# Kernel optimization log

Measured on AMD Instinct MI355X. Metric: run time of the kernel, lower is better.

## Reference

```python
"""Hybrid interleaved decoder trunk: 4 post-norm (DeepNorm) residual layers.

Layer i uses token mixer (i mod 2):
  0 -> gated DeltaNet (short causal conv on q/k/v, per-head decay, chunked delta rule)
  1 -> differential attention (two causal softmax maps per head, learned lambda, rotary)
Every token mixer is followed by a gated ConvFFN (causal depthwise conv, width 3).
x <- LayerNorm(alpha * x + sublayer(x)), alpha = (2*DEPTH)^(1/4).

Inputs:  x (BATCH, SEQ, D_MODEL) float32, positions (BATCH, SEQ) int32, per-layer weights.
Output:  (BATCH, SEQ, D_MODEL).
"""
import math
import jax, jax.numpy as jnp
from jax import lax

D_MODEL = 1024
BATCH = 32
SEQ = 2048
DEPTH = 4

N_MIXERS = 2
N_GDN_LAYERS = (DEPTH + 1) // 2
N_DIFF_LAYERS = DEPTH // 2

GDN_HEADS = 8
GDN_DK = 128
GDN_DV = 128
GDN_QK = GDN_HEADS * GDN_DK
GDN_V = GDN_HEADS * GDN_DV
GDN_CONV = 4
GDN_CHUNK = 64
GDN_IN = 2 * GDN_QK + 2 * GDN_V + 2 * GDN_HEADS

DIFF_HEADS = 8
DIFF_HD = D_MODEL // (2 * DIFF_HEADS)
DIFF_IN = 3 * D_MODEL
DIFF_Q_BLOCK = 128
ROPE_THETA = 10000.0

FFN_HIDDEN = 2816
FFN_CONV = 3

DEEPNORM_ALPHA = (2.0 * DEPTH) ** 0.25
DEEPNORM_BETA = (8.0 * DEPTH) ** -0.25
LN_EPS = 1e-5
RMS_EPS = 1e-6


def layer_norm(x, g, b):
    xf = x.astype(jnp.float32)
    mu = jnp.mean(xf, -1, keepdims=True)
    var = jnp.mean(jnp.square(xf - mu), -1, keepdims=True)
    return ((xf - mu) * lax.rsqrt(var + LN_EPS)).astype(x.dtype) * g + b


def rms_norm(x, w):
    xf = x.astype(jnp.float32)
    return (xf * lax.rsqrt(jnp.mean(xf * xf, -1, keepdims=True) + RMS_EPS)).astype(x.dtype) * w


def l2_norm(x):
    xf = x.astype(jnp.float32)
    return xf * lax.rsqrt(jnp.sum(xf * xf, -1, keepdims=True) + RMS_EPS)


def causal_dwconv(x, w):
    """Causal depthwise conv over positions. x [B,T,C], w [K,C]; y_t = sum_j w[j] x_{t-K+1+j}."""
    K = w.shape[0]
    T = x.shape[1]
    xp = jnp.pad(x, ((0, 0), (K - 1, 0), (0, 0)))
    y = xp[:, K - 1:K - 1 + T] * w[K - 1]
    for j in range(K - 1):
        y = y + xp[:, j:j + T] * w[j]
    return y


def rope_tables(positions, head_dim):
    inv_freq = ROPE_THETA ** (-jnp.arange(0, head_dim, 2, dtype=jnp.float32) / head_dim)
    ang = positions.astype(jnp.float32)[..., None] * inv_freq
    return jnp.cos(ang)[:, :, None, None, :], jnp.sin(ang)[:, :, None, None, :]


def apply_rope(x, cos, sin):
    """Rotate-half rotary on the last axis. x [B,T,H,2,hd], cos/sin [B,T,1,1,hd/2]."""
    xf = x.astype(jnp.float32)
    x1, x2 = jnp.split(xf, 2, -1)
    return jnp.concatenate([x1 * cos - x2 * sin, x2 * cos + x1 * sin], -1).astype(x.dtype)


def gated_delta_rule_chunked(q, k, v, g, beta):
    """S_t = exp(g_t) (I - b_t k_t k_t^T) S_{t-1} + b_t k_t v_t^T,  o_t = S_t^T q_t / sqrt(dk).
    q,k [B,T,H,dk] (unit norm), v [B,T,H,dv], g [B,T,H] (log decay <= 0), beta [B,T,H]."""
    f32 = jnp.float32
    B, T, H, dk = q.shape
    dv = v.shape[-1]
    C = GDN_CHUNK
    N = T // C

    def to_chunks(t):
        t = t.astype(f32).reshape((B, N, C, H) + t.shape[3:])
        return jnp.moveaxis(t, (1, 3), (0, 2))

    q = to_chunks(q) * (dk ** -0.5)
    k = to_chunks(k)
    v = to_chunks(v)
    beta = to_chunks(beta)
    gc = jnp.cumsum(to_chunks(g), axis=-1)
    causal = jnp.tril(jnp.ones((C, C), bool))
    strict = jnp.tril(jnp.ones((C, C), bool), -1)
    decay = jnp.exp(jnp.where(causal, gc[..., :, None] - gc[..., None, :], -jnp.inf))

    kb = k * beta[..., None]
    low = jnp.where(strict, jnp.einsum('nbhid,nbhjd->nbhij', kb, k) * decay, 0.0)
    a_mat = low + jnp.eye(C, dtype=f32)
    rhs = jnp.concatenate([v * beta[..., None], kb * jnp.exp(gc)[..., None]], -1)
    sol = lax.linalg.triangular_solve(a_mat, rhs, left_side=True, lower=True, unit_diagonal=True)
    u, w = sol[..., :dv], sol[..., dv:]

    attn_intra = jnp.where(causal, jnp.einsum('nbhid,nbhjd->nbhij', q, k) * decay, 0.0)
    q_dec = q * jnp.exp(gc)[..., None]
    g_last = gc[..., -1]
    k_dec = k * jnp.exp(g_last[..., None] - gc)[..., None]

    def step(S, xs):
        q_i, k_i, u_i, w_i, a_i, gl = xs
        v_new = u_i - jnp.einsum('bhcd,bhde->bhce', w_i, S)
        o = jnp.einsum('bhcd,bhde->bhce', q_i, S) + jnp.einsum('bhij,bhje->bhie', a_i, v_new)
        S = S * jnp.exp(gl)[..., None, None] + jnp.einsum('bhcd,bhce->bhde', k_i, v_new)
        return S, o

    S0 = jnp.zeros((B, H, dk, dv), f32)
    _, o = lax.scan(step, S0, (q_dec, k_dec, u, w, attn_intra, g_last))
    return jnp.moveaxis(o, (0, 2), (1, 3)).reshape(B, T, H, dv)


def gated_deltanet(x, w_in, conv_w, a_log, dt_bias, norm_w, w_out):
    B, T, _ = x.shape
    h = x @ w_in
    s0 = 2 * GDN_QK + GDN_V
    qkv, gate, a, b = jnp.split(h, [s0, s0 + GDN_V, s0 + GDN_V + GDN_HEADS], axis=-1)
    qkv = jax.nn.silu(causal_dwconv(qkv, conv_w))
    q, k, v = jnp.split(qkv, [GDN_QK, 2 * GDN_QK], axis=-1)
    q = l2_norm(q.reshape(B, T, GDN_HEADS, GDN_DK))
    k = l2_norm(k.reshape(B, T, GDN_HEADS, GDN_DK))
    v = v.reshape(B, T, GDN_HEADS, GDN_DV)
    beta = jax.nn.sigmoid(b.astype(jnp.float32))
    g = -jnp.exp(a_log.astype(jnp.float32)) * jax.nn.softplus(a.astype(jnp.float32) + dt_bias.astype(jnp.float32))
    o = gated_delta_rule_chunked(q, k, v, g, beta).astype(x.dtype)
    o = rms_norm(o, norm_w) * jax.nn.silu(gate.reshape(B, T, GDN_HEADS, GDN_DV))
    return o.reshape(B, T, GDN_V) @ w_out


def diff_attention(x, cos, sin, w_in, lam_q1, lam_k1, lam_q2, lam_k2, subln_w, w_out, lambda_init):
    B, T, _ = x.shape
    q, k, v = jnp.split(x @ w_in, 3, axis=-1)
    q = apply_rope(q.reshape(B, T, DIFF_HEADS, 2, DIFF_HD), cos, sin)
    k = apply_rope(k.reshape(B, T, DIFF_HEADS, 2, DIFF_HD), cos, sin)
    v = v.reshape(B, T, DIFF_HEADS, 2 * DIFF_HD)
    f32 = jnp.float32
    lam = (jnp.exp(jnp.sum(lam_q1.astype(f32) * lam_k1.astype(f32)))
           - jnp.exp(jnp.sum(lam_q2.astype(f32) * lam_k2.astype(f32))) + lambda_init)
    nb = T // DIFF_Q_BLOCK
    q_blocks = jnp.moveaxis(q.reshape(B, nb, DIFF_Q_BLOCK, DIFF_HEADS, 2, DIFF_HD), 1, 0)
    kpos = jnp.arange(T)
    scale = DIFF_HD ** -0.5

    def block(args):
        q_blk, i = args
        s = jnp.einsum('bqhcd,bkhcd->bhcqk', q_blk, k, preferred_element_type=f32) * scale
        qpos = i * DIFF_Q_BLOCK + jnp.arange(DIFF_Q_BLOCK)
        s = jnp.where(kpos[None, :] <= qpos[:, None], s, -jnp.inf)
        p = jax.nn.softmax(s, axis=-1)
        p = p[:, :, 0] - lam * p[:, :, 1]
        return jnp.einsum('bhqk,bkhe->bqhe', p.astype(v.dtype), v)

    o = lax.map(block, (q_blocks, jnp.arange(nb)))
    o = jnp.moveaxis(o, 0, 1).reshape(B, T, DIFF_HEADS, 2 * DIFF_HD)
    o = rms_norm(o, subln_w) * (1.0 - lambda_init)
    return o.reshape(B, T, D_MODEL) @ w_out


def conv_ffn(x, w_up, conv_w, conv_b, w_down):
    h = causal_dwconv(x @ w_up, conv_w) + conv_b
    a, b = jnp.split(h, 2, axis=-1)
    return (jax.nn.silu(a) * b) @ w_down


def setup_inputs(seed: int = 0) -> dict:
    key = jax.random.key(seed)
    ks = jax.random.split(key, 24)
    f32 = jnp.float32
    nrm = lambda k, shape, s: jax.random.normal(k, shape, f32) * s
    x = jax.random.normal(ks[0], (BATCH, SEQ, D_MODEL), f32)
    offset = jax.random.randint(ks[1], (BATCH, 1), 0, 4096, dtype=jnp.int32)
    positions = offset + jnp.arange(SEQ, dtype=jnp.int32)[None, :]
    ng, nd = N_GDN_LAYERS, N_DIFF_LAYERS
    conv_ch = 2 * GDN_QK + GDN_V
    dt = jnp.exp(jax.random.uniform(ks[2], (ng, GDN_HEADS), f32, math.log(1e-3), math.log(1e-1)))
    return {
        "x": x,
        "positions": positions,
        "gdn_w_in": nrm(ks[3], (ng, D_MODEL, GDN_IN), D_MODEL ** -0.5),
        "gdn_conv_w": nrm(ks[4], (ng, GDN_CONV, conv_ch), GDN_CONV ** -0.5),
        "gdn_a_log": jnp.log(jax.random.uniform(ks[5], (ng, GDN_HEADS), f32, 1.0, 16.0)),
        "gdn_dt_bias": dt + jnp.log(-jnp.expm1(-dt)),
        "gdn_norm_w": 1.0 + nrm(ks[6], (ng, GDN_DV), 0.02),
        "gdn_w_out": nrm(ks[7], (ng, GDN_V, D_MODEL), GDN_V ** -0.5 * DEEPNORM_BETA),
        "diff_w_in": nrm(ks[8], (nd, D_MODEL, DIFF_IN), D_MODEL ** -0.5),
        "diff_lam_q1": nrm(ks[9], (nd, DIFF_HD), 0.1),
        "diff_lam_k1": nrm(ks[10], (nd, DIFF_HD), 0.1),
        "diff_lam_q2": nrm(ks[11], (nd, DIFF_HD), 0.1),
        "diff_lam_k2": nrm(ks[12], (nd, DIFF_HD), 0.1),
        "diff_subln_w": 1.0 + nrm(ks[13], (nd, 2 * DIFF_HD), 0.02),
        "diff_w_out": nrm(ks[14], (nd, D_MODEL, D_MODEL), D_MODEL ** -0.5 * DEEPNORM_BETA),
        "ffn_w_up": nrm(ks[15], (DEPTH, D_MODEL, 2 * FFN_HIDDEN), D_MODEL ** -0.5),
        "ffn_conv_w": nrm(ks[16], (DEPTH, FFN_CONV, 2 * FFN_HIDDEN), FFN_CONV ** -0.5),
        "ffn_conv_b": nrm(ks[17], (DEPTH, 2 * FFN_HIDDEN), 0.01),
        "ffn_w_down": nrm(ks[18], (DEPTH, FFN_HIDDEN, D_MODEL), FFN_HIDDEN ** -0.5 * DEEPNORM_BETA),
        "ln_mix_g": 1.0 + nrm(ks[19], (DEPTH, D_MODEL), 0.02),
        "ln_mix_b": nrm(ks[20], (DEPTH, D_MODEL), 0.01),
        "ln_ffn_g": 1.0 + nrm(ks[21], (DEPTH, D_MODEL), 0.02),
        "ln_ffn_b": nrm(ks[22], (DEPTH, D_MODEL), 0.01),
    }


def reference(x, positions, gdn_w_in, gdn_conv_w, gdn_a_log, gdn_dt_bias, gdn_norm_w, gdn_w_out,
              diff_w_in, diff_lam_q1, diff_lam_k1, diff_lam_q2, diff_lam_k2, diff_subln_w, diff_w_out,
              ffn_w_up, ffn_conv_w, ffn_conv_b, ffn_w_down, ln_mix_g, ln_mix_b, ln_ffn_g, ln_ffn_b):
    cos, sin = rope_tables(positions, DIFF_HD)
    for i in range(DEPTH):
        j = i // N_MIXERS
        if i % N_MIXERS == 0:
            m = gated_deltanet(x, gdn_w_in[j], gdn_conv_w[j], gdn_a_log[j], gdn_dt_bias[j],
                               gdn_norm_w[j], gdn_w_out[j])
        else:
            lambda_init = 0.8 - 0.6 * math.exp(-0.3 * i)
            m = diff_attention(x, cos, sin, diff_w_in[j], diff_lam_q1[j], diff_lam_k1[j],
                               diff_lam_q2[j], diff_lam_k2[j], diff_subln_w[j], diff_w_out[j],
                               lambda_init)
        x = layer_norm(DEEPNORM_ALPHA * x + m, ln_mix_g[i], ln_mix_b[i])
        f = conv_ffn(x, ffn_w_up[i], ffn_conv_w[i], ffn_conv_b[i], ffn_w_down[i])
        x = layer_norm(DEEPNORM_ALPHA * x + f, ln_ffn_g[i], ln_ffn_b[i])
    return x
```

## Files before the change

### kernel.hip

```cpp
#include <hip/hip_runtime.h>
#include <hip/hip_cooperative_groups.h>
#include <cstdio>
#include <cstdint>
namespace cg = cooperative_groups;
#ifndef PROBE_REP
#define PROBE_REP 0
#endif
#define REPS(k) for (int rep_ = 0; rep_ < ((PROBE_REP) == (k) ? 2 : 1); ++rep_)
namespace pg8 {
#define PG8_LAS __attribute__((address_space(3)))
typedef unsigned short bf16_t;
typedef short bf16x8 __attribute__((ext_vector_type(8)));
typedef float f32x4 __attribute__((ext_vector_type(4)));
typedef unsigned u32x4 __attribute__((ext_vector_type(4)));
constexpr int BM = 256, BK = 64, HALF = 128, HTB = HALF * BK * 2  , STAGE_BYTES = 8 * HTB, NXCD = 8, WGM = 8;

__host__ __device__ __forceinline__ int lds_byte(int r, int c) { const int st = (r >> 4) * 2 + (c >> 5), rr = r & 15, cc = c & 31, ob = rr * 64 + cc * 2; return st * 1024 + (ob ^ (((ob >> 9) & 1) << 5)); }
__host__ __device__ __forceinline__ void stage_rc(int b, int& R, int& C) { const int st = b / 1024, sb = b % 1024, swz = sb ^ (((sb >> 9) & 1) << 5); R = (st >> 1) * 16 + swz / 64; C = (st & 1) * 32 + (swz % 64) / 2; }
__host__ __device__ __forceinline__ int perm32(int rho) { const int n = rho >> 4, i = rho & 15; return 8 * (i >> 2) + 4 * n + (i & 3); }

struct Unit { int pm, pn; };
struct Gemm { const bf16_t* A; const bf16_t* Bt; int M, N, K, lda; };

struct StaticOrder {
    int nM, nN, nwg, G, c;
    __host__ __device__ void init(int M, int N, int G_, int c_) { nM = M / BM; nN = N / BM; nwg = nM * nN; G = G_; c = c_; }
    __host__ __device__ bool next(int i, Unit& u) const {
        const long L = (long)i * G + c; if (L >= nwg) return false;
        int wgid = (int)L; { const int q = nwg / NXCD, r = nwg % NXCD, xcd = wgid % NXCD, off = wgid / NXCD; wgid = (xcd < r ? xcd * (q + 1) : r * (q + 1) + (xcd - r) * q) + off; }
        const int nig = WGM * nN, gid = wgid / nig, fm = gid * WGM, gsz = (nM - fm) < WGM ? (nM - fm) : WGM;
        u.pm = fm + ((wgid % nig) % gsz); u.pn = (wgid % nig) / gsz; return true;
    }
    __device__ __forceinline__ void a_ready(const Unit&) const {}
    __device__ __forceinline__ void done(const Unit&) const {}
};
typedef float f32x2 __attribute__((ext_vector_type(2)));
typedef __bf16 bf16x2v __attribute__((ext_vector_type(2)));
__device__ __forceinline__ unsigned cvt_pk_bf16(float lo, float hi) { f32x2 v = {lo, hi}; bf16x2v b = __builtin_convertvector(v, bf16x2v); return __builtin_bit_cast(unsigned, b); }

struct EpiBf16 {
    static constexpr bool PERM = true, AFTER_DRAIN = false;
    bf16_t* O; int ldc;
    __device__ __forceinline__ void operator()(const f32x4 (&acc)[2][2][4][2], const Unit& u, int wr, int wc, int fr, int fq) const {
        const int row0 = u.pm * BM + wr * 64 + fr; const int col0 = u.pn * BM + wc * 32 + 8 * fq;
#pragma unroll
        for (int ai = 0; ai < 2; ++ai)
#pragma unroll
            for (int m = 0; m < 4; ++m) { bf16_t* rowp = O + (size_t)(row0 + ai * HALF + m * 16) * ldc + col0;
#pragma unroll
                for (int bj = 0; bj < 2; ++bj) { const f32x4 v0 = acc[ai][bj][m][0], v1 = acc[ai][bj][m][1];
                    u32x4 w; w.x = cvt_pk_bf16(v0[0], v0[1]); w.y = cvt_pk_bf16(v0[2], v0[3]); w.z = cvt_pk_bf16(v1[0], v1[1]); w.w = cvt_pk_bf16(v1[2], v1[3]);
                    *(u32x4*)(rowp + bj * HALF) = w; } }
    }
};
struct EpiResid {
    static constexpr bool PERM = false, AFTER_DRAIN = false;
    const float* base; float* out; int ldc; float alpha;
    __device__ __forceinline__ void operator()(const f32x4 (&acc)[2][2][4][2], const Unit& u, int wr, int wc, int fr, int fq) const {
        const int col0 = u.pn * BM + wc * 32 + 4 * fq;
#pragma unroll
        for (int ai = 0; ai < 2; ++ai)
#pragma unroll
            for (int m = 0; m < 4; ++m) { const int r = ai * HALF + wr * 64 + m * 16 + fr; const size_t off = (size_t)(u.pm * BM + r) * ldc + col0;
#pragma unroll
                for (int bj = 0; bj < 2; ++bj)
#pragma unroll
                    for (int n = 0; n < 2; ++n) { const f32x4 bs = *(const f32x4*)(base + off + bj * HALF + n * 16); const f32x4 o = bs * alpha + acc[ai][bj][m][n];
                        *(f32x4*)(out + off + bj * HALF + n * 16) = o; }
                asm volatile("" ::: "memory"); }
    }
};

template <class Epi, class Sched, bool ALIGN_EPI, bool SP2, int KC, int LDAC>
__device__ __forceinline__ void gemm_phase(PG8_LAS unsigned char* lds, const Gemm g, const Sched& S, const Epi& E) {
    int tid_ = threadIdx.x; asm volatile("" : "+v"(tid_));
    const int tid = tid_, wid = __builtin_amdgcn_readfirstlane(tid >> 6), lane = tid & 63, wr = wid >> 2, wc = wid & 3, fr = lane & 15, fq = lane >> 4;
    constexpr int K = KC, nt = K / BK;
    unsigned voffA[2], voffB[2];
#pragma unroll
    for (int i = 0; i < 2; ++i) { int R, C; stage_rc(tid * 16 + i * 8192, R, C); const int Rb = Epi::PERM ? ((R & ~31) + perm32(R & 31)) : R;
        voffA[i] = (unsigned)(R * LDAC + C) * 2u; voffB[i] = (unsigned)(Rb * K + C) * 2u; }
    const size_t kstep = (size_t)(BK * 2);
    const size_t hstepA = (size_t)HALF * LDAC * 2, hstepB = (size_t)HALF * K * 2;
    const size_t tstepA = 2 * hstepA, tstepB = 2 * hstepB;
    const unsigned ldsw = (unsigned)wid * 1024u;
    const int aoff = lds_byte(wr * 64 + fr, fq * 8), boff = lds_byte(wc * 32 + fr, fq * 8);
#define PG8_SA(b, h) (((b) * 2 + (h)) * HTB)
#define PG8_SB(b, h) ((4 + (b) * 2 + (h)) * HTB)
#define PG8_STAGE(bufoff, gbase, voff) do { _Pragma("unroll") for (int _i = 0; _i < 2; ++_i) \
        __builtin_amdgcn_global_load_lds((const unsigned*)((const char*)(gbase) + (voff)[_i]), (PG8_LAS unsigned*)(lds + (bufoff) + ldsw + _i * 8192), 16, 0, 0); } while (0)
#define PG8_LDA(dst, b, h) do { _Pragma("unroll") for (int m = 0; m < 4; ++m) _Pragma("unroll") for (int k = 0; k < 2; ++k) dst[m][k] = *(const PG8_LAS bf16x8*)(lds + PG8_SA(b, h) + aoff + m * 2048 + k * 1024); } while (0)
#define PG8_LDB(dst, b, h) do { _Pragma("unroll") for (int n = 0; n < 2; ++n) _Pragma("unroll") for (int k = 0; k < 2; ++k) dst[n][k] = *(const PG8_LAS bf16x8*)(lds + PG8_SB(b, h) + boff + n * 2048 + k * 1024); } while (0)
#define PG8_MMA(ai, bj, At, Bt) do { __builtin_amdgcn_s_setprio(1); _Pragma("unroll") for (int m = 0; m < 4; ++m) _Pragma("unroll") for (int n = 0; n < 2; ++n) _Pragma("unroll") for (int k = 0; k < 2; ++k) \
        acc[ai][bj][m][n] = __builtin_amdgcn_mfma_f32_16x16x32_bf16(Bt[n][k], At[m][k], acc[ai][bj][m][n], 0, 0, 0); __builtin_amdgcn_s_setprio(0); } while (0)
#define PG8_WAIT_V(n) asm volatile("s_waitcnt vmcnt(" #n ")" ::: "memory")
#define PG8_WAIT_L(n) asm volatile("s_waitcnt lgkmcnt(" #n ")" ::: "memory")
#define PG8_BAR __builtin_amdgcn_s_barrier()
#define PG8_SCHED __builtin_amdgcn_sched_barrier(0)
    Unit cur, nxt; int ui = 0;
    if (!S.next(0, cur)) return;
    f32x4 acc[2][2][4][2];
#pragma unroll
    for (int a = 0; a < 2; ++a)
#pragma unroll
        for (int b = 0; b < 2; ++b)
#pragma unroll
            for (int m = 0; m < 4; ++m)
#pragma unroll
                for (int n = 0; n < 2; ++n) acc[a][b][m][n] = (f32x4){0.f, 0.f, 0.f, 0.f};
    bf16x8 At[4][2], B0[2][2], B1[2][2];
    const char* cA = (const char*)g.A + (size_t)cur.pm * tstepA; const char* cB = (const char*)g.Bt + (size_t)cur.pn * tstepB;
    S.a_ready(cur);
    if constexpr (SP2) {
        PG8_STAGE(PG8_SB(0, 0), cB, voffB); PG8_STAGE(PG8_SB(0, 1), cB + hstepB, voffB); PG8_STAGE(PG8_SA(0, 0), cA, voffA); PG8_STAGE(PG8_SA(0, 1), cA + hstepA, voffA);
        if (wr == 1) PG8_BAR;
        PG8_WAIT_V(2); PG8_BAR;
        PG8_STAGE(PG8_SB(1, 0), cB + kstep, voffB); PG8_STAGE(PG8_SA(1, 0), cA + kstep, voffA); PG8_STAGE(PG8_SB(1, 1), cB + hstepB + kstep, voffB);
        PG8_WAIT_V(6); PG8_BAR;
    } else {
        PG8_STAGE(PG8_SB(0, 0), cB, voffB); PG8_STAGE(PG8_SA(0, 0), cA, voffA); PG8_STAGE(PG8_SB(0, 1), cB + hstepB, voffB); PG8_STAGE(PG8_SA(0, 1), cA + hstepA, voffA);
        if (wr == 1) PG8_BAR;
        PG8_WAIT_V(4); PG8_BAR;
        PG8_STAGE(PG8_SB(1, 0), cB + kstep, voffB); PG8_STAGE(PG8_SA(1, 0), cA + kstep, voffA); PG8_STAGE(PG8_SB(1, 1), cB + hstepB + kstep, voffB);
        PG8_WAIT_V(6); PG8_BAR;
    }
    for (;;) {
        const bool has_next = S.next(ui + 1, nxt);
        const char* nA = has_next ? (const char*)g.A + (size_t)nxt.pm * tstepA : cA; const char* nB = has_next ? (const char*)g.Bt + (size_t)nxt.pn * tstepB : cB;
        for (int t = 0; t < nt; t += 2) {
            const bool last = (t == nt - 2);
            const char* a1 = cA + (size_t)(t + 1) * kstep;
            const char* a2 = last ? nA : cA + (size_t)(t + 2) * kstep; const char* b2 = last ? nB : cB + (size_t)(t + 2) * kstep;
            const char* a3 = a2 + kstep; const char* b3 = b2 + kstep;
            if (last && has_next) S.a_ready(nxt);
            if constexpr (SP2) {
            PG8_LDB(B0, 0, 0); PG8_LDB(B1, 0, 1); PG8_SCHED; PG8_LDA(At, 0, 0); PG8_STAGE(PG8_SA(1, 1), a1 + hstepA, voffA);
            PG8_WAIT_V(8); PG8_WAIT_L(0); PG8_BAR; PG8_MMA(0, 0, At, B0); PG8_MMA(0, 1, At, B1); PG8_BAR; PG8_SCHED;
            PG8_LDA(At, 0, 1); PG8_STAGE(PG8_SB(0, 0), b2, voffB); PG8_STAGE(PG8_SB(0, 1), b2 + hstepB, voffB); PG8_STAGE(PG8_SA(0, 0), a2, voffA);
            PG8_WAIT_V(8); PG8_WAIT_L(0); PG8_BAR; PG8_MMA(1, 0, At, B0); PG8_MMA(1, 1, At, B1); PG8_BAR; PG8_SCHED;
            PG8_LDB(B0, 1, 0); PG8_LDB(B1, 1, 1); PG8_SCHED; PG8_LDA(At, 1, 0); PG8_STAGE(PG8_SA(0, 1), a2 + hstepA, voffA);
            PG8_WAIT_V(8); PG8_WAIT_L(0); PG8_BAR; PG8_MMA(0, 0, At, B0); PG8_MMA(0, 1, At, B1); PG8_BAR; PG8_SCHED;
            PG8_LDA(At, 1, 1); PG8_STAGE(PG8_SB(1, 0), b3, voffB); PG8_STAGE(PG8_SB(1, 1), b3 + hstepB, voffB); PG8_STAGE(PG8_SA(1, 0), a3, voffA);
            PG8_WAIT_V(8); PG8_WAIT_L(0); PG8_BAR; PG8_MMA(1, 0, At, B0); PG8_MMA(1, 1, At, B1); PG8_BAR; PG8_SCHED;
            } else {
            PG8_LDB(B0, 0, 0); PG8_SCHED; PG8_LDA(At, 0, 0); PG8_STAGE(PG8_SA(1, 1), a1 + hstepA, voffA);
            PG8_WAIT_L(8); PG8_BAR; PG8_WAIT_L(0); PG8_MMA(0, 0, At, B0); PG8_BAR; PG8_SCHED;
            PG8_LDB(B1, 0, 1); PG8_STAGE(PG8_SB(0, 0), b2, voffB);
            PG8_BAR; PG8_WAIT_L(0); PG8_MMA(0, 1, At, B1); PG8_BAR;
            PG8_LDA(At, 0, 1); PG8_STAGE(PG8_SA(0, 0), a2, voffA);
            PG8_BAR; PG8_WAIT_L(0); PG8_MMA(1, 0, At, B0); PG8_BAR; PG8_SCHED;
            PG8_STAGE(PG8_SB(0, 1), b2 + hstepB, voffB);
            PG8_WAIT_V(6); PG8_BAR; PG8_MMA(1, 1, At, B1); PG8_BAR;
            PG8_LDB(B0, 1, 0); PG8_SCHED; PG8_LDA(At, 1, 0); PG8_STAGE(PG8_SA(0, 1), a2 + hstepA, voffA);
            PG8_WAIT_L(8); PG8_BAR; PG8_WAIT_L(0); PG8_MMA(0, 0, At, B0); PG8_BAR; PG8_SCHED;
            PG8_LDB(B1, 1, 1); PG8_STAGE(PG8_SB(1, 0), b3, voffB);
            PG8_BAR; PG8_WAIT_L(0); PG8_MMA(0, 1, At, B1); PG8_BAR;
            PG8_LDA(At, 1, 1); PG8_STAGE(PG8_SA(1, 0), a3, voffA);
            PG8_BAR; PG8_WAIT_L(0); PG8_MMA(1, 0, At, B0); PG8_BAR; PG8_SCHED;
            PG8_STAGE(PG8_SB(1, 1), b3 + hstepB, voffB);
            PG8_WAIT_V(6); PG8_BAR; PG8_MMA(1, 1, At, B1); PG8_BAR;
            }
        }
        if constexpr (ALIGN_EPI) { if (wr == 0) PG8_BAR; }
        if constexpr (!Epi::AFTER_DRAIN) { E(acc, cur, wr, wc, fr, fq); S.done(cur); }
        if (!has_next) break;
#pragma unroll
        for (int a = 0; a < 2; ++a)
#pragma unroll
            for (int b = 0; b < 2; ++b)
#pragma unroll
                for (int m = 0; m < 4; ++m)
#pragma unroll
                    for (int n = 0; n < 2; ++n) acc[a][b][m][n] = (f32x4){0.f, 0.f, 0.f, 0.f};
        cur = nxt; cA = nA; cB = nB; ++ui;
        if constexpr (ALIGN_EPI) { if (wr == 1) PG8_BAR; }
    }
    PG8_WAIT_V(0);
    if constexpr (!ALIGN_EPI) { if (wr == 0) PG8_BAR; }
    PG8_BAR;
    if constexpr (Epi::AFTER_DRAIN) { E.fused(acc, cur, wr, wc, fr, fq, lds, wid, lane); S.done(cur); }
#undef PG8_SA
#undef PG8_SB
#undef PG8_STAGE
#undef PG8_LDA
#undef PG8_LDB
#undef PG8_MMA
#undef PG8_WAIT_V
#undef PG8_WAIT_L
#undef PG8_BAR
#undef PG8_SCHED
}
}

#ifdef NO_GEMMB
#define PH_GEMMB if (0)
#else
#define PH_GEMMB
#endif
#ifdef NO_GEMMR
#define PH_GEMMR if (0)
#else
#define PH_GEMMR
#endif
namespace mk {
#define LAS __attribute__((address_space(3)))
typedef unsigned short bf16_t;
typedef short bf16x8 __attribute__((ext_vector_type(8)));
typedef short s16x4 __attribute__((ext_vector_type(4)));
typedef float f32x4 __attribute__((ext_vector_type(4)));
typedef float f32x16 __attribute__((ext_vector_type(16)));
typedef unsigned u32x4 __attribute__((ext_vector_type(4)));
typedef unsigned u32x2 __attribute__((ext_vector_type(2)));
using pg8::cvt_pk_bf16;

constexpr int NB = 32, T = 2048, D = 1024, M = NB * T, DEPTH = 4;
constexpr int NWAVES = 8, NTHR = 512;
constexpr int GDN_N = 4112, GDN_NMAIN = 4096, DIFF_N = 3072, FFN_H = 2816, FFN_N = 5632;
constexpr float LN_EPS = 1e-5f, RMS_EPS = 1e-6f;
constexpr float ALPHA = 1.6817928305074290f;
constexpr float LOG2E = 1.4426950408889634f;
constexpr int MH = M / 2;

constexpr size_t MiB = 1u << 20;
constexpr size_t WS_W = 2 * MiB;
constexpr size_t W_GWIN = 0, W_GWAB = W_GWIN + 2ull * 4096 * 1024 * 2, W_GWOUT = W_GWAB + 2ull * 16 * 1024 * 2, W_DWIN = W_GWOUT + 2ull * 1024 * 1024 * 2,
                 W_DWOUT = W_DWIN + 2ull * 3072 * 1024 * 2, W_FUP = W_DWOUT + 2ull * 1024 * 1024 * 2, W_FDOWN = W_FUP + 4ull * 5632 * 1024 * 2, W_END = W_FDOWN + 4ull * 1024 * 2816 * 2;
static_assert(WS_W + W_END <= 106 * MiB, "weights region");
constexpr size_t WS_GB = 106 * MiB;
constexpr size_t WS_XN = 112 * MiB;
constexpr size_t WS_H = 240 * MiB;
constexpr size_t WS_ACT = WS_H + 352 * MiB;
constexpr size_t WS_UT = WS_H + 512 * MiB;
constexpr size_t WS_WN = WS_UT + 128 * MiB;
constexpr size_t WS_VT = WS_H + 384 * MiB;
constexpr size_t WS_O = WS_VT + 128 * MiB;
constexpr size_t WS_END = WS_WN + 128 * MiB;
static_assert(WS_END <= 1024 * MiB, "workspace map");
constexpr int LDS_BYTES = 131072 + 2048;

__device__ __forceinline__ float bf2f(unsigned short h) { return __uint_as_float((unsigned)h << 16); }
__device__ __forceinline__ unsigned short f2bf(float f) { return (unsigned short)(cvt_pk_bf16(f, 0.f) & 0xffffu); }
__device__ __forceinline__ float wave_sum(float v) {
#pragma unroll
    for (int o = 1; o < 64; o <<= 1) v += __shfl_xor(v, o);
    return v;
}
__device__ __forceinline__ float silu(float x) { return x / (1.f + __expf(-x)); }
__device__ __forceinline__ void unpack8(const u32x4 v, float (&o)[8]) {
    o[0] = __uint_as_float(v.x << 16); o[1] = __uint_as_float(v.x & 0xffff0000u); o[2] = __uint_as_float(v.y << 16); o[3] = __uint_as_float(v.y & 0xffff0000u);
    o[4] = __uint_as_float(v.z << 16); o[5] = __uint_as_float(v.z & 0xffff0000u); o[6] = __uint_as_float(v.w << 16); o[7] = __uint_as_float(v.w & 0xffff0000u);
}
__device__ __forceinline__ u32x4 pack8(const float (&o)[8]) { u32x4 w; w.x = cvt_pk_bf16(o[0], o[1]); w.y = cvt_pk_bf16(o[2], o[3]); w.z = cvt_pk_bf16(o[4], o[5]); w.w = cvt_pk_bf16(o[6], o[7]); return w; }
__device__ __forceinline__ int crow(int r, int hi) { return (r & 3) + 8 * (r >> 2) + 4 * hi; }
#define LDS_WAIT() asm volatile("s_waitcnt lgkmcnt(0)" ::: "memory")
#define MK_IDS() int tid_ = threadIdx.x; asm volatile("" : "+v"(tid_));   \
    const int tid = tid_, lane = tid & 63, wid = __builtin_amdgcn_readfirstlane(tid >> 6); const int G_ = gridDim.x, gw = blockIdx.x * NWAVES + wid, NGW = G_ * NWAVES, gt = blockIdx.x * NTHR + tid, NGT = G_ * NTHR; \
    (void)lane; (void)wid; (void)gw; (void)NGW; (void)gt; (void)NGT

__device__ __forceinline__ void transpose_item(const float* W, int ldw, int K, int nblk, bf16_t* WT, LAS float* scr, int item, int lane) {
    const int kb = item / nblk, nb = item % nblk, k0 = 64 * kb, n0 = 32 * nb;
#pragma unroll 8
    for (int i = 0; i < 32; ++i) { const int kk = 2 * i + (lane >> 5); scr[kk * 33 + (lane & 31)] = W[(size_t)(k0 + kk) * ldw + n0 + (lane & 31)]; }
    LDS_WAIT();
    const int c = lane & 7;
#pragma unroll
    for (int j = 0; j < 4; ++j) { const int n = (lane >> 3) + 8 * j; const LAS float* s = scr + (8 * c) * 33 + n;
        u32x4 o; o.x = cvt_pk_bf16(s[0 * 33], s[1 * 33]); o.y = cvt_pk_bf16(s[2 * 33], s[3 * 33]); o.z = cvt_pk_bf16(s[4 * 33], s[5 * 33]); o.w = cvt_pk_bf16(s[6 * 33], s[7 * 33]);
        *(u32x4*)(WT + (size_t)(n0 + n) * K + k0 + 8 * c) = o; }
    LDS_WAIT();
}

#define XB_TMO      128
#define XB_XCNT(j)  (256  + 64 * (j))
#define XB_XSUB(j)  (1280 + 64 * (j))
#define XB_XGEN(j)  (2304 + 64 * (j))
#define XB_TOP      3328
#define XB_TOPGEN   3392
#define XCD_BAR_WORDS 3456
#define XB_SPIN_CAP (1u << 18)

__device__ __forceinline__ unsigned xb_ld(unsigned* p)              { return __hip_atomic_load(p, __ATOMIC_RELAXED, __HIP_MEMORY_SCOPE_AGENT); }
__device__ __forceinline__ unsigned xb_add(unsigned* p, unsigned v) { return __hip_atomic_fetch_add(p, v, __ATOMIC_RELAXED, __HIP_MEMORY_SCOPE_AGENT); }
__device__ __forceinline__ unsigned xb_xcc_id() { return (unsigned)__builtin_amdgcn_s_getreg((3 << 11) | 20) & 0xFu; }
#define XB_SPIN(cond, bar) do { unsigned _sp = 0; while (cond) { __builtin_amdgcn_s_sleep(1); \
    if ((++_sp & 255u) == 0u) { if (xb_ld(&(bar)[XB_TMO])) break; if (_sp > XB_SPIN_CAP) { atomicAdd(&(bar)[XB_TMO], 1u); break; } } } } while (0)

struct XcdBarrier {
    unsigned* bar; unsigned x;
    volatile LAS unsigned* st;
};

__device__ __forceinline__ XcdBarrier xcd_barrier_post(unsigned* bar, volatile LAS unsigned* st) {
    XcdBarrier b; b.bar = bar; b.x = xb_xcc_id(); b.st = st;
    if (threadIdx.x == 0) (void)xb_add(&bar[XB_XCNT(b.x)], 1u);
    return b;
}
__device__ __forceinline__ void xcd_barrier_complete(unsigned* bar, unsigned x, unsigned& nloc, unsigned& nx) {
    const unsigned G = gridDim.x * gridDim.y * gridDim.z;
    unsigned sum, cnt, mine, sp = 0u;
    for (;;) {
        sum = 0u; cnt = 0u; mine = 0u;
#pragma unroll
        for (unsigned j = 0; j < 16; ++j) { const unsigned c = xb_ld(&bar[XB_XCNT(j)]); sum += c; cnt += (c > 0u) ? 1u : 0u; mine = (j == x) ? c : mine; }
        if (sum == G) break;
        __builtin_amdgcn_s_sleep(1);
        if ((++sp & 255u) == 0u) { if (xb_ld(&bar[XB_TMO])) break; if (sp > XB_SPIN_CAP) { atomicAdd(&bar[XB_TMO], 1u); break; } }
    }
    nloc = mine > 0u ? mine : 1u; nx = cnt > 0u ? cnt : 1u;
}

__device__ __forceinline__ void xcd_barrier(const XcdBarrier& b) {
    asm volatile("s_waitcnt vmcnt(0)" ::: "memory");
    __syncthreads();
    if (threadIdx.x == 0) {
        unsigned* bar = b.bar;
        __builtin_amdgcn_s_waitcnt(0);
        unsigned nloc = b.st[0], nx = b.st[1];
        if (nloc == 0u) { xcd_barrier_complete(bar, b.x, nloc, nx); b.st[0] = nloc; b.st[1] = nx; }
        const unsigned old = xb_add(&bar[XB_XSUB(b.x)], 1u);
        const unsigned gen = old / nloc;
        if (old + 1u == (gen + 1u) * nloc) {
            __builtin_amdgcn_fence(__ATOMIC_RELEASE, "agent");
            asm volatile("s_waitcnt vmcnt(0)" ::: "memory");
            const unsigned og = xb_add(&bar[XB_TOP], 1u);
            const unsigned tg = og / nx;
            if (og + 1u == (tg + 1u) * nx) xb_add(&bar[XB_TOPGEN], 1u);
            else XB_SPIN(xb_ld(&bar[XB_TOPGEN]) == tg, bar);
            __builtin_amdgcn_fence(__ATOMIC_ACQUIRE, "agent");
            xb_add(&bar[XB_XGEN(b.x)], 1u);
            asm volatile("s_waitcnt vmcnt(0)" ::: "memory");
        } else {
            XB_SPIN(xb_ld(&bar[XB_XGEN(b.x)]) == gen, bar);
            __builtin_amdgcn_fence(__ATOMIC_ACQUIRE, "agent");
            asm volatile("s_waitcnt vmcnt(0)" ::: "memory");
        }
    }
    __syncthreads();
}

struct Params {
    const float* in[23];
    const int* positions;
    float* out;
    unsigned char* ws;
};

__device__ __forceinline__ void prologue(const Params& p, LAS unsigned char* lds) {
    MK_IDS(); const int wave = wid;
    LAS float* scr = (LAS float*)(lds + wave * 16384);
    unsigned char* wsw = p.ws + WS_W;
    constexpr int I_GWIN = 16 * 128, I_SQ = 16 * 32, I_DWIN = 16 * 96, I_FUP = 16 * 176, I_FDN = 44 * 32;
    constexpr int NITEMS = 2 * I_GWIN + 2 * I_SQ + 2 * I_DWIN + 2 * I_SQ + 4 * I_FUP + 4 * I_FDN;
    for (int it = gw; it < NITEMS; it += NGW) {
        int r = it;
        if (r < 2 * I_GWIN) { const int j = r / I_GWIN; r %= I_GWIN; transpose_item(p.in[2] + (size_t)j * 1024 * GDN_N, GDN_N, 1024, 128, (bf16_t*)(wsw + W_GWIN) + (size_t)j * 4096 * 1024, scr, r, lane); continue; } r -= 2 * I_GWIN;
        if (r < 2 * I_SQ) { const int j = r / I_SQ; r %= I_SQ; transpose_item(p.in[7] + (size_t)j * 1024 * 1024, 1024, 1024, 32, (bf16_t*)(wsw + W_GWOUT) + (size_t)j * 1024 * 1024, scr, r, lane); continue; } r -= 2 * I_SQ;
        if (r < 2 * I_DWIN) { const int j = r / I_DWIN; r %= I_DWIN; transpose_item(p.in[8] + (size_t)j * 1024 * DIFF_N, DIFF_N, 1024, 96, (bf16_t*)(wsw + W_DWIN) + (size_t)j * 3072 * 1024, scr, r, lane); continue; } r -= 2 * I_DWIN;
        if (r < 2 * I_SQ) { const int j = r / I_SQ; r %= I_SQ; transpose_item(p.in[14] + (size_t)j * 1024 * 1024, 1024, 1024, 32, (bf16_t*)(wsw + W_DWOUT) + (size_t)j * 1024 * 1024, scr, r, lane); continue; } r -= 2 * I_SQ;
        if (r < 4 * I_FUP) { const int j = r / I_FUP; r %= I_FUP; transpose_item(p.in[15] + (size_t)j * 1024 * FFN_N, FFN_N, 1024, 176, (bf16_t*)(wsw + W_FUP) + (size_t)j * 5632 * 1024, scr, r, lane); continue; } r -= 4 * I_FUP;
        { const int j = r / I_FDN; r %= I_FDN; transpose_item(p.in[18] + (size_t)j * 2816 * 1024, 1024, 2816, 32, (bf16_t*)(wsw + W_FDOWN) + (size_t)j * 1024 * 2816, scr, r, lane); }
    }
    for (int e = gt; e < 2 * 16 * 1024; e += NGT) { const int j = e >> 14, n = (e >> 10) & 15, k = e & 1023;
        ((bf16_t*)(wsw + W_GWAB))[e] = f2bf(p.in[2][(size_t)j * 1024 * GDN_N + (size_t)k * GDN_N + GDN_NMAIN + n]); }
    const f32x4* x4 = (const f32x4*)p.in[0]; u32x4* xn = (u32x4*)(p.ws + WS_XN);
    for (int e = gt; e < M * D / 8; e += NGT) { const f32x4 a = x4[2 * e], b = x4[2 * e + 1]; u32x4 w; w.x = cvt_pk_bf16(a[0], a[1]); w.y = cvt_pk_bf16(a[2], a[3]); w.z = cvt_pk_bf16(b[0], b[1]); w.w = cvt_pk_bf16(b[2], b[3]); xn[e] = w; }
}

__device__ __forceinline__ void ln_phase(float* X, bf16_t* XN, const float* g, const float* b) {
    MK_IDS();
    f32x4 gv[4], bv[4];
#pragma unroll
    for (int j = 0; j < 4; ++j) { gv[j] = ((const f32x4*)g)[lane + 64 * j]; bv[j] = ((const f32x4*)b)[lane + 64 * j]; }
    for (int m = gw; m < M; m += NGW) {
        f32x4* xr = (f32x4*)(X + (size_t)m * D) + lane;
        f32x4 v[4]; float s = 0.f;
#pragma unroll
        for (int j = 0; j < 4; ++j) { v[j] = xr[64 * j]; s += (v[j][0] + v[j][1]) + (v[j][2] + v[j][3]); }
        const float mean = wave_sum(s) * (1.f / D); float s2 = 0.f;
#pragma unroll
        for (int j = 0; j < 4; ++j) { v[j] = v[j] - mean; s2 += (v[j][0] * v[j][0] + v[j][1] * v[j][1]) + (v[j][2] * v[j][2] + v[j][3] * v[j][3]); }
        const float rstd = 1.f / sqrtf(wave_sum(s2) * (1.f / D) + LN_EPS);
        u32x2* o8 = (u32x2*)(XN + (size_t)m * D) + lane;
#pragma unroll
        for (int j = 0; j < 4; ++j) { const f32x4 o = v[j] * rstd * gv[j] + bv[j]; xr[64 * j] = o; u32x2 w; w.x = cvt_pk_bf16(o[0], o[1]); w.y = cvt_pk_bf16(o[2], o[3]); o8[64 * j] = w; }
    }
}

__device__ __forceinline__ void ffn_act_phase(const bf16_t* Hh  , bf16_t* ACT  , const float* cw  , const float* cb  ) {
    MK_IDS();
    constexpr int RB = 16, NCG = FFN_H / 8;
    for (int item = gt; item < (MH / RB) * NCG; item += NGT) {
        const int mb = item / NCG, cgp = item % NCG, col = cgp * 8, r0 = mb * RB;
        float wa[3][8], wb[3][8], ba[8], bb[8];
#pragma unroll
        for (int j = 0; j < 3; ++j)
#pragma unroll
            for (int h = 0; h < 2; ++h) { const f32x4 a = *(const f32x4*)(cw + j * FFN_N + col + 4 * h), b = *(const f32x4*)(cw + j * FFN_N + FFN_H + col + 4 * h);
#pragma unroll
                for (int e = 0; e < 4; ++e) { wa[j][4 * h + e] = a[e]; wb[j][4 * h + e] = b[e]; } }
#pragma unroll
        for (int h = 0; h < 2; ++h) { const f32x4 a = *(const f32x4*)(cb + col + 4 * h), b = *(const f32x4*)(cb + FFN_H + col + 4 * h);
#pragma unroll
            for (int e = 0; e < 4; ++e) { ba[4 * h + e] = a[e]; bb[4 * h + e] = b[e]; } }
        float a2[8], a1[8], b2[8], b1[8];
        const bool first = (r0 % T) == 0;
        if (first) {
#pragma unroll
            for (int e = 0; e < 8; ++e) { a2[e] = 0.f; a1[e] = 0.f; b2[e] = 0.f; b1[e] = 0.f; }
        } else {
            unpack8(*(const u32x4*)(Hh + (size_t)(r0 - 2) * FFN_N + col), a2); unpack8(*(const u32x4*)(Hh + (size_t)(r0 - 1) * FFN_N + col), a1);
            unpack8(*(const u32x4*)(Hh + (size_t)(r0 - 2) * FFN_N + FFN_H + col), b2); unpack8(*(const u32x4*)(Hh + (size_t)(r0 - 1) * FFN_N + FFN_H + col), b1);
        }
#pragma unroll 4
        for (int rr = 0; rr < RB; ++rr) {
            float a0[8], b0[8], o[8];
            unpack8(*(const u32x4*)(Hh + (size_t)(r0 + rr) * FFN_N + col), a0); unpack8(*(const u32x4*)(Hh + (size_t)(r0 + rr) * FFN_N + FFN_H + col), b0);
#pragma unroll
            for (int e = 0; e < 8; ++e) {
                const float ya = wa[0][e] * a2[e] + wa[1][e] * a1[e] + wa[2][e] * a0[e] + ba[e];
                const float yb = wb[0][e] * b2[e] + wb[1][e] * b1[e] + wb[2][e] * b0[e] + bb[e];
                o[e] = silu(ya) * yb; a2[e] = a1[e]; a1[e] = a0[e]; b2[e] = b1[e]; b1[e] = b0[e];
            }
            *(u32x4*)(ACT + (size_t)(r0 + rr) * FFN_H + col) = pack8(o);
        }
    }
}

__device__ __forceinline__ void gdn_ab_phase(const bf16_t* XN, const bf16_t* wabT  , const float* a_log, const float* dt_bias, float* G, float* BETA) {
    MK_IDS();
    const int n = lane & 15, q4 = lane >> 4, h = n & 7;
    const float al = -__expf(a_log[h]), db = dt_bias[h];
    for (int it = gw; it < M / 16; it += NGW) {
        const int m0 = it * 16;
        f32x4 acc = {0.f, 0.f, 0.f, 0.f};
        const bf16_t* ap = XN + (size_t)(m0 + n) * D + 8 * q4;
        const bf16_t* bp = wabT + (size_t)n * D + 8 * q4;
#pragma unroll 8
        for (int ks = 0; ks < 32; ++ks) { const bf16x8 a = *(const bf16x8*)(ap + 32 * ks), b = *(const bf16x8*)(bp + 32 * ks); acc = __builtin_amdgcn_mfma_f32_16x16x32_bf16(a, b, acc, 0, 0, 0); }
#pragma unroll
        for (int i = 0; i < 4; ++i) { const int m = m0 + 4 * q4 + i; const float v = acc[i];
            if (n < 8) { const float x = v + db; const float sp = x > 20.f ? x : log1pf(__expf(x)); G[(size_t)m * 8 + h] = al * sp; }
            else BETA[(size_t)m * 8 + h] = 1.f / (1.f + __expf(-v)); }
    }
}

__device__ __forceinline__ void conv_silu16(const bf16_t* hp, int t, const float* cw, float (&y)[16]) {
#pragma unroll
    for (int c = 0; c < 16; ++c) y[c] = 0.f;
#pragma unroll
    for (int j = 0; j < 4; ++j) {
        if (t - 3 + j >= 0) {
            float x[16];
            const bf16_t* rp = hp + (ptrdiff_t)(j - 3) * GDN_NMAIN;
            { float t8[8]; unpack8(*(const u32x4*)rp, t8);
#pragma unroll
              for (int c = 0; c < 8; ++c) x[c] = t8[c];
              unpack8(*(const u32x4*)(rp + 8), t8);
#pragma unroll
              for (int c = 0; c < 8; ++c) x[8 + c] = t8[c]; }
#pragma unroll
            for (int q = 0; q < 4; ++q) { const f32x4 w = *(const f32x4*)(cw + j * 3072 + 4 * q);
#pragma unroll
                for (int e = 0; e < 4; ++e) y[4 * q + e] += w[e] * x[4 * q + e]; }
        }
    }
#pragma unroll
    for (int c = 0; c < 16; ++c) y[c] = silu(y[c]);
}
__device__ __forceinline__ float sumsq16_8lanes(const float (&y)[16]) {
    float s = 0.f;
#pragma unroll
    for (int c = 0; c < 16; ++c) s += y[c] * y[c];
    s += __shfl_xor(s, 1); s += __shfl_xor(s, 2); s += __shfl_xor(s, 4);
    return s;
}
__device__ __forceinline__ void lds_store16(LAS unsigned char* p, const float (&y)[16]) {
    u32x4 a, b; a.x = cvt_pk_bf16(y[0], y[1]); a.y = cvt_pk_bf16(y[2], y[3]); a.z = cvt_pk_bf16(y[4], y[5]); a.w = cvt_pk_bf16(y[6], y[7]);
    b.x = cvt_pk_bf16(y[8], y[9]); b.y = cvt_pk_bf16(y[10], y[11]); b.z = cvt_pk_bf16(y[12], y[13]); b.w = cvt_pk_bf16(y[14], y[15]);
    *(LAS u32x4*)p = a; *(LAS u32x4*)(p + 16) = b;
}
__device__ __forceinline__ bf16x8 lds_frag16(const LAS unsigned char* p) { return *(const LAS bf16x8*)p; }
__device__ __forceinline__ bf16x8 lds_frag8x2(const LAS unsigned char* p0, const LAS unsigned char* p1) {
    const s16x4 a = *(const LAS s16x4*)p0, b = *(const LAS s16x4*)p1; return (bf16x8){a[0], a[1], a[2], a[3], b[0], b[1], b[2], b[3]};
}

constexpr int GA_GC = 0, GA_BT = 256, GA_Q = 512, GA_K = GA_Q + 64 * 272, GA_VB = GA_K + 64 * 272, GA_KBE = GA_VB + 128 * 144, GA_L = GA_KBE + 128 * 144, GA_T = GA_L + 64 * 64 * 4, GA_END = GA_T + 64 * 144;
static_assert(GA_END <= 131072 && GA_L % 16 == 0 && GA_T % 16 == 0, "GDN phase A LDS map");
constexpr int GB_GC = 0, GB_Q = 512, GB_W = GB_Q + 64 * 272, GB_KD = GB_W + 64 * 272, GB_UT = GB_KD + 128 * 144, GB_AT = GB_UT + 128 * 144, GB_O = GB_AT + 64 * 144, GB_END = GB_O + 64 * 528;
static_assert(GB_END <= 131072 && GB_O % 16 == 0, "GDN phase B LDS map");


template <int I, int J> __device__ __forceinline__ void inv_row(float& s0, float& s1, const float lr, const float (&t)[64]) {
    if constexpr (J + 8 <= I) {
        int a0, a1, a2, a3, a4, a5, a6, a7;
        asm volatile("v_readlane_b32 %2, %10, %19\n\tv_readlane_b32 %3, %10, %19+1\n\tv_readlane_b32 %4, %10, %19+2\n\tv_readlane_b32 %5, %10, %19+3\n\t"
                     "v_readlane_b32 %6, %10, %19+4\n\tv_readlane_b32 %7, %10, %19+5\n\tv_readlane_b32 %8, %10, %19+6\n\tv_readlane_b32 %9, %10, %19+7\n\t"
                     "v_fma_f32 %0, -%11, %2, %0\n\tv_fma_f32 %1, -%12, %3, %1\n\tv_fma_f32 %0, -%13, %4, %0\n\tv_fma_f32 %1, -%14, %5, %1\n\t"
                     "v_fma_f32 %0, -%15, %6, %0\n\tv_fma_f32 %1, -%16, %7, %1\n\tv_fma_f32 %0, -%17, %8, %0\n\tv_fma_f32 %1, -%18, %9, %1"
                     : "+v"(s0), "+v"(s1), "=&s"(a0), "=&s"(a1), "=&s"(a2), "=&s"(a3), "=&s"(a4), "=&s"(a5), "=&s"(a6), "=&s"(a7)
                     : "v"(lr), "v"(t[J]), "v"(t[J + 1]), "v"(t[J + 2]), "v"(t[J + 3]), "v"(t[J + 4]), "v"(t[J + 5]), "v"(t[J + 6]), "v"(t[J + 7]), "i"(J));
        inv_row<I, J + 8>(s0, s1, lr, t);
    } else {
#pragma unroll
        for (int j = J; j < I; ++j) { const float lj = __int_as_float(__builtin_amdgcn_readlane(__float_as_int(lr), j)); if (j & 1) s1 -= lj * t[j]; else s0 -= lj * t[j]; }
    }
}
template <int I0> __device__ __forceinline__ void inv_rows8(const LAS float* Lp, const float flane, float (&t)[64]) {
    float lr[8];
#pragma unroll
    for (int k = 0; k < 8; ++k) lr[k] = Lp[(I0 + k) * 64];
#define INV_ROW(k) { float s0 = 1.f - fminf(fabsf(flane - (float)(I0 + k)), 1.f), s1 = 0.f; inv_row<I0 + k, 0>(s0, s1, lr[k], t); t[I0 + k] = s0 + s1; }
    INV_ROW(0) INV_ROW(1) INV_ROW(2) INV_ROW(3) INV_ROW(4) INV_ROW(5) INV_ROW(6) INV_ROW(7)
#undef INV_ROW
}

__device__ __forceinline__ void gdn_phase_a(const bf16_t* H, const float* G, const float* BETA, const float* convw  , bf16_t* UT, bf16_t* WN, bf16_t* ATT, LAS unsigned char* lds) {
    MK_IDS();
    LAS float* gcs = (LAS float*)(lds + GA_GC); LAS float* bts = (LAS float*)(lds + GA_BT); LAS float* Ls = (LAS float*)(lds + GA_L);
    for (int it = blockIdx.x; it < 256 * 32; it += gridDim.x) {
        const int bh = it & 255, n = it >> 8, b = bh >> 3, h = bh & 7, m0 = b * T + n * 64;
        if (wid == 0) { const float g = G[(size_t)(m0 + lane) * 8 + h]; float c = g;
#pragma unroll
            for (int o = 1; o < 64; o <<= 1) { const float t = __shfl_up(c, o); if (lane >= o) c += t; }
            gcs[lane] = c; bts[lane] = BETA[(size_t)(m0 + lane) * 8 + h]; }
        __syncthreads();
        {
            const int r = tid >> 3, c0 = (tid & 7) * 16, t = n * 64 + r; const bf16_t* hp = H + (size_t)(m0 + r) * GDN_NMAIN + h * 128 + c0;
            const float gcr = gcs[r], btr = bts[r], egc = __expf(gcr);
            float y[16];
            conv_silu16(hp, t, convw + h * 128 + c0, y);
            { const float rinv = rsqrtf(sumsq16_8lanes(y) + RMS_EPS) * 0.08838834764831845f;
#pragma unroll
              for (int c = 0; c < 16; ++c) y[c] *= rinv; lds_store16(lds + GA_Q + r * 272 + c0 * 2, y); }
            conv_silu16(hp + 1024, t, convw + 1024 + h * 128 + c0, y);
            { const float rinv = rsqrtf(sumsq16_8lanes(y) + RMS_EPS);
#pragma unroll
              for (int c = 0; c < 16; ++c) y[c] *= rinv; lds_store16(lds + GA_K + r * 272 + c0 * 2, y);
              const float sc = btr * egc;
#pragma unroll
              for (int c = 0; c < 16; ++c) *(LAS bf16_t*)(lds + GA_KBE + (c0 + c) * 144 + r * 2) = f2bf(y[c] * sc); }
            conv_silu16(hp + 2048, t, convw + 2048 + h * 128 + c0, y);
#pragma unroll
            for (int c = 0; c < 16; ++c) *(LAS bf16_t*)(lds + GA_VB + (c0 + c) * 144 + r * 2) = f2bf(y[c] * btr);
        }
        __syncthreads();
        {
            const int which = wid >> 2, bi = (wid >> 1) & 1, bj = wid & 1, l31 = lane & 31, hi = lane >> 5;
            f32x16 acc = {};
            if (!(bi == 0 && bj == 1)) {
                const LAS unsigned char* ap = lds + (which ? GA_Q : GA_K) + (32 * bi + l31) * 272 + hi * 16;
                const LAS unsigned char* bp = lds + GA_K + (32 * bj + l31) * 272 + hi * 16;
#pragma unroll
                for (int ks = 0; ks < 8; ++ks) acc = __builtin_amdgcn_mfma_f32_32x32x16_bf16(lds_frag16(ap + ks * 32), lds_frag16(bp + ks * 32), acc, 0, 0, 0);
            }
            const int j = 32 * bj + l31; const float gcj = gcs[j];
#pragma unroll
            for (int r = 0; r < 16; ++r) { const int i = 32 * bi + crow(r, hi); const float dec = __expf(fminf(gcs[i] - gcj, 0.f));
                if (which == 0) Ls[i * 64 + j] = (i > j) ? bts[i] * acc[r] * dec : 0.f;
                else ATT[((size_t)it * 64 + i) * 64 + j] = f2bf((i >= j) ? acc[r] * dec : 0.f); }
        }
        __syncthreads();
        if (wid == 0) {
            float t[64]; const float flane = (float)lane;
            const LAS float* Lp = Ls + lane; asm volatile("" : "+v"(Lp));
            LAS unsigned char* Tp = lds + GA_T + lane * 2; asm volatile("" : "+v"(Tp));
            inv_rows8<0>(Lp, flane, t); inv_rows8<8>(Lp, flane, t); inv_rows8<16>(Lp, flane, t); inv_rows8<24>(Lp, flane, t);
            inv_rows8<32>(Lp, flane, t); inv_rows8<40>(Lp, flane, t); inv_rows8<48>(Lp, flane, t); inv_rows8<56>(Lp, flane, t);
#pragma unroll
            for (int i = 0; i < 64; ++i) *(LAS bf16_t*)(Tp + i * 144) = f2bf(t[i]);
        }
        __syncthreads();
        {
            const int bi = wid >> 2, fb = wid & 3, l31 = lane & 31, hi = lane >> 5, nks = bi ? 4 : 2;
            f32x16 au = {}, aw = {};
            const LAS unsigned char* tp = lds + GA_T + (32 * bi + l31) * 144 + hi * 16;
            const LAS unsigned char* vp = lds + GA_VB + (32 * fb + l31) * 144 + hi * 16;
            const LAS unsigned char* kp = lds + GA_KBE + (32 * fb + l31) * 144 + hi * 16;
            for (int ks = 0; ks < nks; ++ks) { const bf16x8 tf = lds_frag16(tp + ks * 32);
                au = __builtin_amdgcn_mfma_f32_32x32x16_bf16(tf, lds_frag16(vp + ks * 32), au, 0, 0, 0);
                aw = __builtin_amdgcn_mfma_f32_32x32x16_bf16(lds_frag16(kp + ks * 32), tf, aw, 0, 0, 0); }
            bf16_t* up = UT + ((size_t)it * 128 + 32 * fb + l31) * 64 + 32 * bi + 4 * hi;
            bf16_t* wp = WN + ((size_t)it * 64 + 32 * bi + l31) * 128 + 32 * fb + 4 * hi;
#pragma unroll
            for (int g = 0; g < 4; ++g) { u32x2 a, w; a.x = cvt_pk_bf16(au[4 * g], au[4 * g + 1]); a.y = cvt_pk_bf16(au[4 * g + 2], au[4 * g + 3]);
                w.x = cvt_pk_bf16(-aw[4 * g], -aw[4 * g + 1]); w.y = cvt_pk_bf16(-aw[4 * g + 2], -aw[4 * g + 3]);
                *(u32x2*)(up + 8 * g) = a; *(u32x2*)(wp + 8 * g) = w; }
        }
        __syncthreads();
    }
}

__device__ __forceinline__ void gdn_phase_b(bf16_t* H, const float* G, const float* convw, const float* normw  , const bf16_t* UT, const bf16_t* WN, const bf16_t* ATT, LAS unsigned char* lds) {
    MK_IDS();
    LAS float* gcs = (LAS float*)(lds + GB_GC);
    const int n16 = lane & 15, q4 = lane >> 4;
    for (int bh = blockIdx.x; bh < 256; bh += gridDim.x) {
        const int b = bh >> 3, h = bh & 7;
        f32x4 S[8];
#pragma unroll
        for (int s = 0; s < 8; ++s) S[s] = (f32x4){0.f, 0.f, 0.f, 0.f};
        for (int n = 0; n < 32; ++n) {
            const int it = n * 256 + bh, m0 = b * T + n * 64;
            if (wid == 0) { float c = G[(size_t)(m0 + lane) * 8 + h];
#pragma unroll
                for (int o = 1; o < 64; o <<= 1) { const float t = __shfl_up(c, o); if (lane >= o) c += t; }
                gcs[lane] = c; }
            __syncthreads();
            const float glast = gcs[63];
            {
                const int r = tid >> 3, c0 = (tid & 7) * 16, t = n * 64 + r; const bf16_t* hp = H + (size_t)(m0 + r) * GDN_NMAIN + h * 128 + c0;
                const float gcr = gcs[r];
                float y[16];
                conv_silu16(hp, t, convw + h * 128 + c0, y);
                { const float sc = rsqrtf(sumsq16_8lanes(y) + RMS_EPS) * 0.08838834764831845f * __expf(gcr);
#pragma unroll
                  for (int c = 0; c < 16; ++c) y[c] *= sc; lds_store16(lds + GB_Q + r * 272 + c0 * 2, y); }
                conv_silu16(hp + 1024, t, convw + 1024 + h * 128 + c0, y);
                { const float sc = rsqrtf(sumsq16_8lanes(y) + RMS_EPS) * __expf(glast - gcr);
#pragma unroll
                  for (int c = 0; c < 16; ++c) *(LAS bf16_t*)(lds + GB_KD + (c0 + c) * 144 + r * 2) = f2bf(y[c] * sc); }
                const u32x4* wsrc = (const u32x4*)(WN + (size_t)it * 8192); const u32x4* usrc = (const u32x4*)(UT + (size_t)it * 8192); const u32x4* asrc = (const u32x4*)(ATT + (size_t)it * 4096);
#pragma unroll
                for (int i = 0; i < 2; ++i) { const int ci = tid + 512 * i;
                    *(LAS u32x4*)(lds + GB_W + (ci >> 4) * 272 + (ci & 15) * 16) = wsrc[ci];
                    *(LAS u32x4*)(lds + GB_UT + (ci >> 3) * 144 + (ci & 7) * 16) = usrc[ci]; }
                *(LAS u32x4*)(lds + GB_AT + (tid >> 3) * 144 + (tid & 7) * 16) = asrc[tid];
            }
            __syncthreads();
            {
                bf16x8 Sf[4];
#pragma unroll
                for (int ks = 0; ks < 4; ++ks) { u32x4 w; w.x = cvt_pk_bf16(S[2 * ks][0], S[2 * ks][1]); w.y = cvt_pk_bf16(S[2 * ks][2], S[2 * ks][3]);
                    w.z = cvt_pk_bf16(S[2 * ks + 1][0], S[2 * ks + 1][1]); w.w = cvt_pk_bf16(S[2 * ks + 1][2], S[2 * ks + 1][3]); Sf[ks] = __builtin_bit_cast(bf16x8, w); }
                f32x4 vn[4];
#pragma unroll
                for (int mt = 0; mt < 4; ++mt) {
                    const s16x4 u4 = *(const LAS s16x4*)(lds + GB_UT + (16 * wid + n16) * 144 + (16 * mt + 4 * q4) * 2);
                    vn[mt] = (f32x4){bf2f((unsigned short)u4[0]), bf2f((unsigned short)u4[1]), bf2f((unsigned short)u4[2]), bf2f((unsigned short)u4[3])};
                    const LAS unsigned char* ap = lds + GB_W + (16 * mt + n16) * 272 + 8 * q4;
#pragma unroll
                    for (int ks = 0; ks < 4; ++ks) vn[mt] = __builtin_amdgcn_mfma_f32_16x16x32_bf16(lds_frag8x2(ap + ks * 64, ap + ks * 64 + 32), Sf[ks], vn[mt], 0, 0, 0);
                }
                bf16x8 Vf[2];
#pragma unroll
                for (int kt = 0; kt < 2; ++kt) { u32x4 w; w.x = cvt_pk_bf16(vn[2 * kt][0], vn[2 * kt][1]); w.y = cvt_pk_bf16(vn[2 * kt][2], vn[2 * kt][3]);
                    w.z = cvt_pk_bf16(vn[2 * kt + 1][0], vn[2 * kt + 1][1]); w.w = cvt_pk_bf16(vn[2 * kt + 1][2], vn[2 * kt + 1][3]); Vf[kt] = __builtin_bit_cast(bf16x8, w); }
#pragma unroll
                for (int mt = 0; mt < 4; ++mt) {
                    f32x4 o = {0.f, 0.f, 0.f, 0.f};
                    const LAS unsigned char* qp = lds + GB_Q + (16 * mt + n16) * 272 + 8 * q4;
#pragma unroll
                    for (int ks = 0; ks < 4; ++ks) o = __builtin_amdgcn_mfma_f32_16x16x32_bf16(lds_frag8x2(qp + ks * 64, qp + ks * 64 + 32), Sf[ks], o, 0, 0, 0);
                    const LAS unsigned char* atp = lds + GB_AT + (16 * mt + n16) * 144 + 8 * q4;
#pragma unroll
                    for (int kt = 0; kt < 2; ++kt) if (kt == 0 || mt >= 2) o = __builtin_amdgcn_mfma_f32_16x16x32_bf16(lds_frag8x2(atp + kt * 64, atp + kt * 64 + 32), Vf[kt], o, 0, 0, 0);
#pragma unroll
                    for (int i = 0; i < 4; ++i) *(LAS float*)(lds + GB_O + (16 * mt + 4 * q4 + i) * 528 + (16 * wid + n16) * 4) = o[i];
                }
                const float eg = __expf(glast);
#pragma unroll
                for (int st = 0; st < 8; ++st) { S[st] = S[st] * eg;
                    const LAS unsigned char* kp = lds + GB_KD + (16 * st + n16) * 144 + 8 * q4;
#pragma unroll
                    for (int kt = 0; kt < 2; ++kt) S[st] = __builtin_amdgcn_mfma_f32_16x16x32_bf16(lds_frag8x2(kp + kt * 64, kp + kt * 64 + 32), Vf[kt], S[st], 0, 0, 0); }
            }
            __syncthreads();
            {
                const int r = tid >> 3, c0 = (tid & 7) * 16;
                float o[16];
#pragma unroll
                for (int q = 0; q < 4; ++q) { const f32x4 v = *(const LAS f32x4*)(lds + GB_O + r * 528 + (c0 + 4 * q) * 4); o[4 * q] = v[0]; o[4 * q + 1] = v[1]; o[4 * q + 2] = v[2]; o[4 * q + 3] = v[3]; }
                const float rstd = rsqrtf(sumsq16_8lanes(o) * (1.f / 128.f) + RMS_EPS);
                bf16_t* hp = H + (size_t)(m0 + r) * GDN_NMAIN + h * 128 + c0;
                float gt[16];
                { float t8[8]; unpack8(*(const u32x4*)(hp + 3072), t8);
#pragma unroll
                  for (int c = 0; c < 8; ++c) gt[c] = t8[c];
                  unpack8(*(const u32x4*)(hp + 3072 + 8), t8);
#pragma unroll
                  for (int c = 0; c < 8; ++c) gt[8 + c] = t8[c]; }
                float res[16];
#pragma unroll
                for (int c = 0; c < 16; ++c) res[c] = o[c] * rstd * normw[c0 + c] * silu(gt[c]);
                u32x4 a, bq; a.x = cvt_pk_bf16(res[0], res[1]); a.y = cvt_pk_bf16(res[2], res[3]); a.z = cvt_pk_bf16(res[4], res[5]); a.w = cvt_pk_bf16(res[6], res[7]);
                bq.x = cvt_pk_bf16(res[8], res[9]); bq.y = cvt_pk_bf16(res[10], res[11]); bq.z = cvt_pk_bf16(res[12], res[13]); bq.w = cvt_pk_bf16(res[14], res[15]);
                *(u32x4*)(hp + 2048) = a; *(u32x4*)(hp + 2048 + 8) = bq;
            }
        }
        __syncthreads();
    }
}

__device__ __forceinline__ void diff_prep_phase(bf16_t* H  , const int* positions, bf16_t* VT  , LAS unsigned char* lds) {
    MK_IDS();
    for (int item = gt; item < M * 4; item += NGT) {
        const int m = item >> 2, g4 = item & 3; const float pos = (float)positions[m];
        float cs[8], sn[8];
#pragma unroll
        for (int e = 0; e < 8; ++e) { const float inv = exp2f(-(float)(8 * g4 + e) * (13.287712379549449f / 32.f)); sincosf(pos * inv, &sn[e], &cs[e]); }
        bf16_t* rowp = H + (size_t)m * DIFF_N + 8 * g4;
#pragma unroll 4
        for (int blk = 0; blk < 32; ++blk) {
            bf16_t* p1 = rowp + (blk >> 4) * 1024 + (blk & 15) * 64; const float sc = (blk < 16) ? 0.125f * LOG2E : 1.f;
            float x1[8], x2[8], y1[8], y2[8]; unpack8(*(const u32x4*)p1, x1); unpack8(*(const u32x4*)(p1 + 32), x2);
#pragma unroll
            for (int e = 0; e < 8; ++e) { y1[e] = (x1[e] * cs[e] - x2[e] * sn[e]) * sc; y2[e] = (x2[e] * cs[e] + x1[e] * sn[e]) * sc; }
            *(u32x4*)p1 = pack8(y1); *(u32x4*)(p1 + 32) = pack8(y2);
        }
    }
    LAS unsigned char* scr = lds + wid * 16384;
    for (int item = gw; item < NB * 32 * 16; item += NGW) {
        const int dvh = item & 1, h = (item >> 1) & 7, tb = (item >> 4) & 31, b = item >> 9;
        const bf16_t* src = H + ((size_t)b * T + tb * 64) * DIFF_N + 2048 + h * 128 + dvh * 64;
#pragma unroll
        for (int i = 0; i < 8; ++i) { const int row = (lane >> 3) + 8 * i, ch = lane & 7; *(LAS u32x4*)(scr + row * 144 + ch * 16) = *(const u32x4*)(src + (size_t)row * DIFF_N + ch * 8); }
        LDS_WAIT();
        bf16_t* dst = VT + (((size_t)b * 8 + h) * 128 + dvh * 64 + lane) * T + tb * 64;
#pragma unroll
        for (int k = 0; k < 8; ++k) { unsigned short v[8];
#pragma unroll
            for (int e = 0; e < 8; ++e) v[e] = *(const LAS bf16_t*)(scr + (8 * k + e) * 144 + lane * 2);
            u32x4 w; w.x = v[0] | ((unsigned)v[1] << 16); w.y = v[2] | ((unsigned)v[3] << 16); w.z = v[4] | ((unsigned)v[5] << 16); w.w = v[6] | ((unsigned)v[7] << 16);
            *(u32x4*)(dst + 8 * k) = w; }
        LDS_WAIT();
    }
}

constexpr int AT_STAGE = 36864, AT_K = 0, AT_V = 64 * 272;
__device__ __forceinline__ void diff_attn_phase(const bf16_t* H, const bf16_t* VT, bf16_t* O, const float* lq1, const float* lk1, const float* lq2, const float* lk2, const float* subw, float lambda_init,
                                                LAS unsigned char* lds) {
    MK_IDS();
    const float lam = __expf(wave_sum(lq1[lane] * lk1[lane])) - __expf(wave_sum(lq2[lane] * lk2[lane])) + lambda_init;
    const int c = wid >> 2, rg = wid & 3, l31 = lane & 31, hi = lane >> 5;
    for (int bh = blockIdx.x; bh < 256; bh += gridDim.x) {
        const int b = bh >> 3, h = bh & 7;
        const bf16_t* Kg = H + (size_t)b * T * DIFF_N + 1024 + h * 128;
        const bf16_t* Vg = VT + (size_t)bh * 128 * T;
        for (int ui = 0; ui < 16; ++ui) {
            const int qb = (ui & 1) ? (15 - (ui >> 1)) : (ui >> 1);
            const int q0w = 128 * qb + 32 * rg, nt = 2 * qb + 2;
            bf16x8 qf[4];
            { const bf16_t* qp = H + ((size_t)b * T + q0w + l31) * DIFF_N + h * 128 + c * 64 + 8 * hi;
#pragma unroll
              for (int d0 = 0; d0 < 4; ++d0) qf[d0] = *(const bf16x8*)(qp + 16 * d0); }
            f32x16 o[4];
#pragma unroll
            for (int d = 0; d < 4; ++d) o[d] = (f32x16){};
            float mrun = -1e30f, lrun = 0.f;
            u32x4 pk[2], pv[2];
#define AT_LOAD(j) do { _Pragma("unroll") for (int i_ = 0; i_ < 2; ++i_) { const int ci = tid + 512 * i_; \
                pk[i_] = *(const u32x4*)(Kg + (size_t)((j) * 64 + (ci >> 4)) * DIFF_N + (ci & 15) * 8); \
                pv[i_] = *(const u32x4*)(Vg + (size_t)(ci >> 3) * T + (j) * 64 + (ci & 7) * 8); } } while (0)
            AT_LOAD(0);
            for (int j = 0; j < nt; ++j) {
                LAS unsigned char* st = lds + (j & 1) * AT_STAGE;
#pragma unroll
                for (int i_ = 0; i_ < 2; ++i_) { const int ci = tid + 512 * i_;
                    *(LAS u32x4*)(st + AT_K + (ci >> 4) * 272 + (ci & 15) * 16) = pk[i_];
                    *(LAS u32x4*)(st + AT_V + (ci >> 3) * 144 + (ci & 7) * 16) = pv[i_]; }
                __syncthreads();
                if (j + 1 < nt) AT_LOAD(j + 1);
                if (64 * j <= q0w + 31) {
                    f32x16 p[2];
#pragma unroll
                    for (int kb = 0; kb < 2; ++kb) { p[kb] = (f32x16){};
                        const LAS unsigned char* kp = st + AT_K + (32 * kb + l31) * 272 + c * 128 + hi * 16;
#pragma unroll
                        for (int d0 = 0; d0 < 4; ++d0) p[kb] = __builtin_amdgcn_mfma_f32_32x32x16_bf16(lds_frag16(kp + d0 * 32), qf[d0], p[kb], 0, 0, 0); }
                    if (64 * j + 63 > q0w) {
                        const int q = q0w + l31;
#pragma unroll
                        for (int kb = 0; kb < 2; ++kb)
#pragma unroll
                            for (int r = 0; r < 16; ++r) { const int kv = 64 * j + 32 * kb + crow(r, hi); if (kv > q) p[kb][r] = -1e30f; }
                    }
                    float mx = p[0][0];
#pragma unroll
                    for (int kb = 0; kb < 2; ++kb)
#pragma unroll
                        for (int r = 0; r < 16; ++r) mx = fmaxf(mx, p[kb][r]);
                    mx = fmaxf(mx, __shfl_xor(mx, 32));
                    const float mnew = fmaxf(mrun, mx), al = exp2f(mrun - mnew); mrun = mnew;
                    float ls = 0.f;
#pragma unroll
                    for (int kb = 0; kb < 2; ++kb)
#pragma unroll
                        for (int r = 0; r < 16; ++r) { p[kb][r] = exp2f(p[kb][r] - mnew); ls += p[kb][r]; }
                    lrun = lrun * al + ls;
#pragma unroll
                    for (int d = 0; d < 4; ++d) o[d] = o[d] * al;
#pragma unroll
                    for (int kb = 0; kb < 2; ++kb)
#pragma unroll
                        for (int s = 0; s < 2; ++s) {
                            u32x4 w; w.x = cvt_pk_bf16(p[kb][8 * s], p[kb][8 * s + 1]); w.y = cvt_pk_bf16(p[kb][8 * s + 2], p[kb][8 * s + 3]);
                            w.z = cvt_pk_bf16(p[kb][8 * s + 4], p[kb][8 * s + 5]); w.w = cvt_pk_bf16(p[kb][8 * s + 6], p[kb][8 * s + 7]);
                            const bf16x8 pf = __builtin_bit_cast(bf16x8, w);
                            const LAS unsigned char* vp = st + AT_V + l31 * 144 + (32 * kb + 16 * s + 4 * hi) * 2;
#pragma unroll
                            for (int d = 0; d < 4; ++d) o[d] = __builtin_amdgcn_mfma_f32_32x32x16_bf16(lds_frag8x2(vp + d * 32 * 144, vp + d * 32 * 144 + 16), pf, o[d], 0, 0, 0);
                        }
                }
            }
#undef AT_LOAD
            const float ltot = lrun + __shfl_xor(lrun, 32);
            const float inv = (c ? lam : 1.f) / ltot;
            __syncthreads();
            LAS float* xch = (LAS float*)lds + rg * 4096;
            if (c == 1) {
#pragma unroll
                for (int d = 0; d < 4; ++d)
#pragma unroll
                    for (int r = 0; r < 16; ++r) xch[(d * 16 + r) * 64 + lane] = o[d][r] * inv;
            }
            __syncthreads();
            if (c == 0) {
                float ss = 0.f;
#pragma unroll
                for (int d = 0; d < 4; ++d)
#pragma unroll
                    for (int r = 0; r < 16; ++r) { const float v = o[d][r] * inv - xch[(d * 16 + r) * 64 + lane]; o[d][r] = v; ss += v * v; }
                ss += __shfl_xor(ss, 32);
                const float rstd = rsqrtf(ss * (1.f / 128.f) + RMS_EPS) * (1.f - lambda_init);
                bf16_t* op = O + ((size_t)b * T + q0w + l31) * D + h * 128 + 4 * hi;
#pragma unroll
                for (int d = 0; d < 4; ++d)
#pragma unroll
                    for (int g = 0; g < 4; ++g) { const int dv = 32 * d + 8 * g + 4 * hi; const f32x4 sw = *(const f32x4*)(subw + dv);
                        u32x2 w; w.x = cvt_pk_bf16(o[d][4 * g] * rstd * sw[0], o[d][4 * g + 1] * rstd * sw[1]); w.y = cvt_pk_bf16(o[d][4 * g + 2] * rstd * sw[2], o[d][4 * g + 3] * rstd * sw[3]);
                        *(u32x2*)(op + 32 * d + 8 * g) = w; }
            }
            __syncthreads();
        }
    }
}

__global__ void __launch_bounds__(NTHR, 2) fwd_megakernel(Params p) {
    extern __shared__ __attribute__((aligned(16))) unsigned char lds_raw[];
    LAS unsigned char* lds = (LAS unsigned char*)lds_raw;
    cg::grid_group grid = cg::this_grid();
    volatile LAS unsigned* bst = (volatile LAS unsigned*)(lds + 131072 + 1024);
    if (threadIdx.x < 2) bst[threadIdx.x] = 0u;
    __syncthreads();
    const XcdBarrier xbar = xcd_barrier_post((unsigned*)p.ws, bst);
    const int G = gridDim.x;
    unsigned char* ws = p.ws; unsigned char* wsw = ws + WS_W;
    bf16_t* XN = (bf16_t*)(ws + WS_XN); bf16_t* Hb = (bf16_t*)(ws + WS_H);
    float* Gb = (float*)(ws + WS_GB); float* BETAb = Gb + (size_t)M * 8;

#ifndef NO_PRO
    REPS(4) prologue(p, lds);
#endif
    grid.sync();
    for (int layer = 0; layer < DEPTH; ++layer) {
        const int j = layer >> 1;
        const float* resid = (layer == 0) ? p.in[0] : p.out;
        if ((layer & 1) == 0) {
            {   pg8::Gemm g{XN, (const bf16_t*)(wsw + W_GWIN) + (size_t)j * 4096 * 1024, M, GDN_NMAIN, D, D}; pg8::StaticOrder S; S.init(M, GDN_NMAIN, G, (int)blockIdx.x);
                pg8::EpiBf16 E{Hb, GDN_NMAIN};
                REPS(1) PH_GEMMB pg8::gemm_phase<pg8::EpiBf16, pg8::StaticOrder, true, true, D, D>(lds, g, S, E); }
#ifndef NO_AB
            REPS(4) gdn_ab_phase(XN, (const bf16_t*)(wsw + W_GWAB) + (size_t)j * 16 * 1024, p.in[4] + j * 8, p.in[5] + j * 8, Gb, BETAb);
#endif
            xcd_barrier(xbar);
#ifndef NO_GA
            REPS(2) gdn_phase_a(Hb, Gb, BETAb, p.in[3] + (size_t)j * 4 * 3072, (bf16_t*)(ws + WS_UT), (bf16_t*)(ws + WS_WN), (bf16_t*)(ws + WS_XN), lds);
#endif
            xcd_barrier(xbar);
#ifndef NO_GB
            REPS(6) gdn_phase_b(Hb, Gb, p.in[3] + (size_t)j * 4 * 3072, p.in[6] + j * 128, (const bf16_t*)(ws + WS_UT), (const bf16_t*)(ws + WS_WN), (const bf16_t*)(ws + WS_XN), lds);
#endif
            xcd_barrier(xbar);
            {   pg8::Gemm g{Hb + 2048, (const bf16_t*)(wsw + W_GWOUT) + (size_t)j * 1024 * 1024, M, D, D, GDN_NMAIN}; pg8::StaticOrder S; S.init(M, D, G, (int)blockIdx.x);
                pg8::EpiResid E{resid, p.out, D, ALPHA};
                PH_GEMMR pg8::gemm_phase<pg8::EpiResid, pg8::StaticOrder, true, true, D, GDN_NMAIN>(lds, g, S, E); }
        } else {
            const float lambda_init = 0.8f - 0.6f * expf(-0.3f * (float)layer);
            {   pg8::Gemm g{XN, (const bf16_t*)(wsw + W_DWIN) + (size_t)j * 3072 * 1024, M, DIFF_N, D, D}; pg8::StaticOrder S; S.init(M, DIFF_N, G, (int)blockIdx.x);
                pg8::EpiBf16 E{Hb, DIFF_N};
                REPS(1) PH_GEMMB pg8::gemm_phase<pg8::EpiBf16, pg8::StaticOrder, true, true, D, D>(lds, g, S, E); }
            xcd_barrier(xbar);
#ifndef NO_PREP
            diff_prep_phase(Hb, p.positions, (bf16_t*)(ws + WS_VT), lds);
#endif
            xcd_barrier(xbar);
#ifndef NO_ATT
            REPS(3) diff_attn_phase(Hb, (const bf16_t*)(ws + WS_VT), (bf16_t*)(ws + WS_O), p.in[9] + j * 64, p.in[10] + j * 64, p.in[11] + j * 64, p.in[12] + j * 64, p.in[13] + j * 128, lambda_init, lds);
#endif
            xcd_barrier(xbar);
            {   pg8::Gemm g{(const bf16_t*)(ws + WS_O), (const bf16_t*)(wsw + W_DWOUT) + (size_t)j * 1024 * 1024, M, D, D, D}; pg8::StaticOrder S; S.init(M, D, G, (int)blockIdx.x);
                pg8::EpiResid E{resid, p.out, D, ALPHA};
                PH_GEMMR pg8::gemm_phase<pg8::EpiResid, pg8::StaticOrder, true, true, D, D>(lds, g, S, E); }
        }
        xcd_barrier(xbar);
#ifndef NO_LN
        ln_phase(p.out, XN, p.in[19] + layer * D, p.in[20] + layer * D);
#endif
        xcd_barrier(xbar);
        for (int half = 0; half < 2; ++half) {
            bf16_t* ACT = (bf16_t*)(ws + WS_ACT);
            {   pg8::Gemm g{XN + (size_t)half * MH * D, (const bf16_t*)(wsw + W_FUP) + (size_t)layer * 5632 * 1024, MH, FFN_N, D, D}; pg8::StaticOrder S; S.init(MH, FFN_N, G, (int)blockIdx.x);
                pg8::EpiBf16 E{Hb, FFN_N};
                REPS(1) PH_GEMMB pg8::gemm_phase<pg8::EpiBf16, pg8::StaticOrder, true, true, D, D>(lds, g, S, E); }
            xcd_barrier(xbar);
#ifndef NO_ACT
            REPS(4) ffn_act_phase(Hb, ACT, p.in[16] + (size_t)layer * 3 * FFN_N, p.in[17] + (size_t)layer * FFN_N);
#endif
            xcd_barrier(xbar);
            {   pg8::Gemm g{ACT, (const bf16_t*)(wsw + W_FDOWN) + (size_t)layer * 1024 * 2816, MH, D, FFN_H, FFN_H}; pg8::StaticOrder S; S.init(MH, D, G, (int)blockIdx.x);
                pg8::EpiResid E{p.out + (size_t)half * MH * D, p.out + (size_t)half * MH * D, D, ALPHA};
                PH_GEMMR pg8::gemm_phase<pg8::EpiResid, pg8::StaticOrder, true, true, FFN_H, FFN_H>(lds, g, S, E); }
        }
        xcd_barrier(xbar);
#ifndef NO_LN
        ln_phase(p.out, XN, p.in[21] + layer * D, p.in[22] + layer * D);
        if (PROBE_REP == 5) { for (int e_ = 0; e_ < 12; ++e_) xcd_barrier(xbar); }
#endif
        xcd_barrier(xbar);
    }
}
}

extern "C" void kernel_launch(void* const* d_in, const int* in_sizes, int n_in, void* d_out, int out_size, void* d_ws, size_t ws_size, hipStream_t stream) {
    static int grid = 0;
    if (grid == 0) {
        if (n_in != 23 || ws_size < mk::WS_END) { fprintf(stderr, "kernel_launch: unexpected n_in %d / ws_size %zu (need %zu)\n", n_in, ws_size, (size_t)mk::WS_END); grid = -1; return; }
        int dev = 0, cus = 0, per_cu = 0;
        hipGetDevice(&dev); hipDeviceGetAttribute(&cus, hipDeviceAttributeMultiprocessorCount, dev);
        if (hipFuncSetAttribute((const void*)mk::fwd_megakernel, hipFuncAttributeMaxDynamicSharedMemorySize, mk::LDS_BYTES) != hipSuccess) { fprintf(stderr, "kernel_launch: hipFuncSetAttribute failed\n"); grid = -1; return; }
        if (hipOccupancyMaxActiveBlocksPerMultiprocessor(&per_cu, (const void*)mk::fwd_megakernel, mk::NTHR, mk::LDS_BYTES) != hipSuccess || per_cu < 1) { fprintf(stderr, "kernel_launch: occupancy query gave %d\n", per_cu); per_cu = 1; }
        (void)hipGetLastError();
        grid = cus * per_cu;
        fprintf(stderr, "kernel_launch: grid %d (cus %d x %d)\n", grid, cus, per_cu);
    }
    if (grid < 0) return;
    mk::Params p{};
    for (int i = 0; i < 23; ++i) p.in[i] = (const float*)d_in[i];
    p.positions = (const int*)d_in[1]; p.out = (float*)d_out; p.ws = (unsigned char*)d_ws;
    if (hipMemsetAsync(d_ws, 0, 16384, stream) != hipSuccess) { fprintf(stderr, "kernel_launch: memset failed\n"); return; }
    void* args[] = {&p};
    hipError_t e = hipLaunchCooperativeKernel((const void*)mk::fwd_megakernel, dim3(grid), dim3(mk::NTHR), args, mk::LDS_BYTES, stream);
    if (e != hipSuccess) fprintf(stderr, "cooperative launch failed: %s (grid %d)\n", hipGetErrorString(e), grid);
}
```

Before: 14.43 ms.

## Fuse FFN conv+gate into up-proj epilogue and restructure GDN chunk phases

```diff
diff --git a/kernel.hip b/kernel.hip
--- a/kernel.hip
+++ b/kernel.hip
@@ -68,6 +68,70 @@
                     for (int n = 0; n < 2; ++n) { const f32x4 bs = *(const f32x4*)(base + off + bj * HALF + n * 16); const f32x4 o = bs * alpha + acc[ai][bj][m][n];
                         *(f32x4*)(out + off + bj * HALF + n * 16) = o; }
                 asm volatile("" ::: "memory"); }
+    }
+};
+
+__device__ __forceinline__ float dpp_ror1(float v) { float r; asm volatile("s_nop 1\n\tv_mov_b32_dpp %0, %1 row_ror:1 row_mask:0xf bank_mask:0xf" : "=&v"(r) : "v"(v)); return r; }
+__device__ __forceinline__ float dpp_ror2(float v) { float r; asm volatile("s_nop 1\n\tv_mov_b32_dpp %0, %1 row_ror:2 row_mask:0xf bank_mask:0xf" : "=&v"(r) : "v"(v)); return r; }
+__device__ __forceinline__ float silu_f(float x) { return x / (1.f + __expf(-x)); }
+struct EpiFfnAct {
+    static constexpr bool PERM = true, AFTER_DRAIN = false;
+    bf16_t* ACT; const float* cw; const float* cb; float* HALO; float* HALO2; PG8_LAS float* hl;
+    __device__ __forceinline__ void operator()(const f32x4 (&acc)[2][2][4][2], const Unit& u, int wr, int wc, int fr, int fq) const {
+        const int cc0 = wc * 32 + 8 * fq, colA = u.pn * 128 + cc0;
+        if (fr >= 14) {
+#pragma unroll
+            for (int ai = 0; ai < 2; ++ai) { PG8_LAS float* hp = hl + ((2 * ai + wr) * 2 + (fr - 14)) * 256 + cc0;
+#pragma unroll
+                for (int bj = 0; bj < 2; ++bj)
+#pragma unroll
+                    for (int n = 0; n < 2; ++n) *(PG8_LAS f32x4*)(hp + bj * 128 + 4 * n) = acc[ai][bj][3][n]; }
+            if (wr == 1) { float* gp = HALO + ((size_t)u.pm * 2 + (fr - 14)) * 5632 + colA;
+#pragma unroll
+                for (int bj = 0; bj < 2; ++bj)
+#pragma unroll
+                    for (int n = 0; n < 2; ++n) *(f32x4*)(gp + bj * 2816 + 4 * n) = acc[1][bj][3][n]; }
+        }
+        if (fr < 2 && wr == 0) { float* gp = HALO2 + ((size_t)u.pm * 2 + fr) * 5632 + colA;
+#pragma unroll
+            for (int bj = 0; bj < 2; ++bj)
+#pragma unroll
+                for (int n = 0; n < 2; ++n) *(f32x4*)(gp + bj * 2816 + 4 * n) = acc[0][bj][0][n]; }
+        asm volatile("s_waitcnt lgkmcnt(0)" ::: "memory"); __builtin_amdgcn_s_barrier(); asm volatile("" ::: "memory");
+#pragma unroll
+        for (int n = 0; n < 2; ++n) {
+            f32x4 wa[3], wb[3];
+#pragma unroll
+            for (int j = 0; j < 3; ++j) { wa[j] = *(const f32x4*)(cw + j * 5632 + colA + 4 * n); wb[j] = *(const f32x4*)(cw + j * 5632 + 2816 + colA + 4 * n); }
+            const f32x4 ba = *(const f32x4*)(cb + colA + 4 * n), bb = *(const f32x4*)(cb + 2816 + colA + 4 * n);
+#pragma unroll
+            for (int ai = 0; ai < 2; ++ai) {
+                const int strip = 2 * ai + wr;
+                f32x4 h1a = {0.f, 0.f, 0.f, 0.f}, h2a = h1a, h1b = h1a, h2b = h1a;
+                if (strip > 0) { const PG8_LAS float* hp = hl + ((strip - 1) * 2) * 256 + cc0 + 4 * n;
+                    h2a = *(const PG8_LAS f32x4*)hp; h1a = *(const PG8_LAS f32x4*)(hp + 256); h2b = *(const PG8_LAS f32x4*)(hp + 128); h1b = *(const PG8_LAS f32x4*)(hp + 256 + 128); }
+#pragma unroll
+                for (int m = 0; m < 4; ++m) {
+                    const f32x4 ca = acc[ai][0][m][n], cbv = acc[ai][1][m][n];
+                    float o[4];
+#pragma unroll
+                    for (int e = 0; e < 4; ++e) {
+                        float x1a, x2a, x1b, x2b;
+                        if (m > 0) { x1a = dpp_ror1(acc[ai][0][m > 0 ? m - 1 : 0][n][e]); x2a = dpp_ror2(acc[ai][0][m > 0 ? m - 1 : 0][n][e]); x1b = dpp_ror1(acc[ai][1][m > 0 ? m - 1 : 0][n][e]); x2b = dpp_ror2(acc[ai][1][m > 0 ? m - 1 : 0][n][e]); }
+                        else { x1a = h1a[e]; x2a = (fr == 0) ? h2a[e] : h1a[e]; x1b = h1b[e]; x2b = (fr == 0) ? h2b[e] : h1b[e]; }
+                        const float r1a = dpp_ror1(ca[e]), r2a = dpp_ror2(ca[e]), r1b = dpp_ror1(cbv[e]), r2b = dpp_ror2(cbv[e]);
+                        const float p1a = (fr == 0) ? x1a : r1a, p2a = (fr < 2) ? x2a : r2a;
+                        const float p1b = (fr == 0) ? x1b : r1b, p2b = (fr < 2) ? x2b : r2b;
+                        const float ya = wa[0][e] * p2a + wa[1][e] * p1a + wa[2][e] * ca[e] + ba[e];
+                        const float yb = wb[0][e] * p2b + wb[1][e] * p1b + wb[2][e] * cbv[e] + bb[e];
+                        o[e] = silu_f(ya) * yb;
+                    }
+                    typedef unsigned u32x2 __attribute__((ext_vector_type(2)));
+                    u32x2 w; w.x = cvt_pk_bf16(o[0], o[1]); w.y = cvt_pk_bf16(o[2], o[3]);
+                    *(u32x2*)(ACT + (size_t)(u.pm * BM + ai * HALF + wr * 64 + m * 16 + fr) * 2816 + colA + 4 * n) = w;
+                }
+            }
+        }
     }
 };
 
@@ -229,14 +293,16 @@
 constexpr size_t WS_GB = 106 * MiB;
 constexpr size_t WS_XN = 112 * MiB;
 constexpr size_t WS_H = 240 * MiB;
-constexpr size_t WS_ACT = WS_H + 352 * MiB;
+constexpr size_t WS_ACT = WS_H;
+constexpr size_t WS_HALO = WS_H + 352 * MiB;
+constexpr size_t WS_HALO2 = WS_HALO + 12 * MiB;
 constexpr size_t WS_UT = WS_H + 512 * MiB;
 constexpr size_t WS_WN = WS_UT + 128 * MiB;
 constexpr size_t WS_VT = WS_H + 384 * MiB;
 constexpr size_t WS_O = WS_VT + 128 * MiB;
 constexpr size_t WS_END = WS_WN + 128 * MiB;
 static_assert(WS_END <= 1024 * MiB, "workspace map");
-constexpr int LDS_BYTES = 131072 + 2048;
+constexpr int LDS_BYTES = 131072 + 2048 + 8192;
 
 __device__ __forceinline__ float bf2f(unsigned short h) { return __uint_as_float((unsigned)h << 16); }
 __device__ __forceinline__ unsigned short f2bf(float f) { return (unsigned short)(cvt_pk_bf16(f, 0.f) & 0xffffu); }
@@ -257,8 +323,9 @@
     const int tid = tid_, lane = tid & 63, wid = __builtin_amdgcn_readfirstlane(tid >> 6); const int G_ = gridDim.x, gw = blockIdx.x * NWAVES + wid, NGW = G_ * NWAVES, gt = blockIdx.x * NTHR + tid, NGT = G_ * NTHR; \
     (void)lane; (void)wid; (void)gw; (void)NGW; (void)gt; (void)NGT
 
-__device__ __forceinline__ void transpose_item(const float* W, int ldw, int K, int nblk, bf16_t* WT, LAS float* scr, int item, int lane) {
+template <bool UPPERM = false> __device__ __forceinline__ void transpose_item(const float* W, int ldw, int K, int nblk, bf16_t* WT, LAS float* scr, int item, int lane) {
     const int kb = item / nblk, nb = item % nblk, k0 = 64 * kb, n0 = 32 * nb;
+    const int r0 = UPPERM ? (n0 < FFN_H ? 256 * (n0 >> 7) + (n0 & 127) : 256 * ((n0 - FFN_H) >> 7) + 128 + ((n0 - FFN_H) & 127)) : n0;
 #pragma unroll 8
     for (int i = 0; i < 32; ++i) { const int kk = 2 * i + (lane >> 5); scr[kk * 33 + (lane & 31)] = W[(size_t)(k0 + kk) * ldw + n0 + (lane & 31)]; }
     LDS_WAIT();
@@ -266,7 +333,7 @@
 #pragma unroll
     for (int j = 0; j < 4; ++j) { const int n = (lane >> 3) + 8 * j; const LAS float* s = scr + (8 * c) * 33 + n;
         u32x4 o; o.x = cvt_pk_bf16(s[0 * 33], s[1 * 33]); o.y = cvt_pk_bf16(s[2 * 33], s[3 * 33]); o.z = cvt_pk_bf16(s[4 * 33], s[5 * 33]); o.w = cvt_pk_bf16(s[6 * 33], s[7 * 33]);
-        *(u32x4*)(WT + (size_t)(n0 + n) * K + k0 + 8 * c) = o; }
+        *(u32x4*)(WT + (size_t)(r0 + n) * K + k0 + 8 * c) = o; }
     LDS_WAIT();
 }
 
@@ -357,7 +424,7 @@
         if (r < 2 * I_SQ) { const int j = r / I_SQ; r %= I_SQ; transpose_item(p.in[7] + (size_t)j * 1024 * 1024, 1024, 1024, 32, (bf16_t*)(wsw + W_GWOUT) + (size_t)j * 1024 * 1024, scr, r, lane); continue; } r -= 2 * I_SQ;
         if (r < 2 * I_DWIN) { const int j = r / I_DWIN; r %= I_DWIN; transpose_item(p.in[8] + (size_t)j * 1024 * DIFF_N, DIFF_N, 1024, 96, (bf16_t*)(wsw + W_DWIN) + (size_t)j * 3072 * 1024, scr, r, lane); continue; } r -= 2 * I_DWIN;
         if (r < 2 * I_SQ) { const int j = r / I_SQ; r %= I_SQ; transpose_item(p.in[14] + (size_t)j * 1024 * 1024, 1024, 1024, 32, (bf16_t*)(wsw + W_DWOUT) + (size_t)j * 1024 * 1024, scr, r, lane); continue; } r -= 2 * I_SQ;
-        if (r < 4 * I_FUP) { const int j = r / I_FUP; r %= I_FUP; transpose_item(p.in[15] + (size_t)j * 1024 * FFN_N, FFN_N, 1024, 176, (bf16_t*)(wsw + W_FUP) + (size_t)j * 5632 * 1024, scr, r, lane); continue; } r -= 4 * I_FUP;
+        if (r < 4 * I_FUP) { const int j = r / I_FUP; r %= I_FUP; transpose_item<true>(p.in[15] + (size_t)j * 1024 * FFN_N, FFN_N, 1024, 176, (bf16_t*)(wsw + W_FUP) + (size_t)j * 5632 * 1024, scr, r, lane); continue; } r -= 4 * I_FUP;
         { const int j = r / I_FDN; r %= I_FDN; transpose_item(p.in[18] + (size_t)j * 2816 * 1024, 1024, 2816, 32, (bf16_t*)(wsw + W_FDOWN) + (size_t)j * 1024 * 2816, scr, r, lane); }
     }
     for (int e = gt; e < 2 * 16 * 1024; e += NGT) { const int j = e >> 14, n = (e >> 10) & 15, k = e & 1023;
@@ -386,43 +453,27 @@
     }
 }
 
-__device__ __forceinline__ void ffn_act_phase(const bf16_t* Hh  , bf16_t* ACT  , const float* cw  , const float* cb  ) {
+__device__ __forceinline__ void ffn_fixup_phase(bf16_t* ACT, const float* HALO, const float* HALO2, const float* cw, const float* cb) {
     MK_IDS();
-    constexpr int RB = 16, NCG = FFN_H / 8;
-    for (int item = gt; item < (MH / RB) * NCG; item += NGT) {
-        const int mb = item / NCG, cgp = item % NCG, col = cgp * 8, r0 = mb * RB;
-        float wa[3][8], wb[3][8], ba[8], bb[8];
-#pragma unroll
-        for (int j = 0; j < 3; ++j)
-#pragma unroll
-            for (int h = 0; h < 2; ++h) { const f32x4 a = *(const f32x4*)(cw + j * FFN_N + col + 4 * h), b = *(const f32x4*)(cw + j * FFN_N + FFN_H + col + 4 * h);
-#pragma unroll
-                for (int e = 0; e < 4; ++e) { wa[j][4 * h + e] = a[e]; wb[j][4 * h + e] = b[e]; } }
-#pragma unroll
-        for (int h = 0; h < 2; ++h) { const f32x4 a = *(const f32x4*)(cb + col + 4 * h), b = *(const f32x4*)(cb + FFN_H + col + 4 * h);
-#pragma unroll
-            for (int e = 0; e < 4; ++e) { ba[4 * h + e] = a[e]; bb[4 * h + e] = b[e]; } }
-        float a2[8], a1[8], b2[8], b1[8];
-        const bool first = (r0 % T) == 0;
-        if (first) {
-#pragma unroll
-            for (int e = 0; e < 8; ++e) { a2[e] = 0.f; a1[e] = 0.f; b2[e] = 0.f; b1[e] = 0.f; }
-        } else {
-            unpack8(*(const u32x4*)(Hh + (size_t)(r0 - 2) * FFN_N + col), a2); unpack8(*(const u32x4*)(Hh + (size_t)(r0 - 1) * FFN_N + col), a1);
-            unpack8(*(const u32x4*)(Hh + (size_t)(r0 - 2) * FFN_N + FFN_H + col), b2); unpack8(*(const u32x4*)(Hh + (size_t)(r0 - 1) * FFN_N + FFN_H + col), b1);
-        }
-#pragma unroll 4
-        for (int rr = 0; rr < RB; ++rr) {
-            float a0[8], b0[8], o[8];
-            unpack8(*(const u32x4*)(Hh + (size_t)(r0 + rr) * FFN_N + col), a0); unpack8(*(const u32x4*)(Hh + (size_t)(r0 + rr) * FFN_N + FFN_H + col), b0);
-#pragma unroll
-            for (int e = 0; e < 8; ++e) {
-                const float ya = wa[0][e] * a2[e] + wa[1][e] * a1[e] + wa[2][e] * a0[e] + ba[e];
-                const float yb = wb[0][e] * b2[e] + wb[1][e] * b1[e] + wb[2][e] * b0[e] + bb[e];
-                o[e] = silu(ya) * yb; a2[e] = a1[e]; a1[e] = a0[e]; b2[e] = b1[e]; b1[e] = b0[e];
-            }
-            *(u32x4*)(ACT + (size_t)(r0 + rr) * FFN_H + col) = pack8(o);
-        }
+    constexpr int NCG = FFN_H / 4;
+    for (int item = gt; item < (M / 256) * NCG; item += NGT) {
+        const int pm = item / NCG, col = (item % NCG) * 4;
+        if ((pm & 7) == 0) continue;
+        f32x4 wa[3], wb[3];
+#pragma unroll
+        for (int j = 0; j < 3; ++j) { wa[j] = *(const f32x4*)(cw + j * FFN_N + col); wb[j] = *(const f32x4*)(cw + j * FFN_N + FFN_H + col); }
+        const f32x4 ba = *(const f32x4*)(cb + col), bb = *(const f32x4*)(cb + FFN_H + col);
+        const float* hp = HALO + (size_t)(pm - 1) * 2 * FFN_N + col; const float* h2 = HALO2 + (size_t)pm * 2 * FFN_N + col;
+        const f32x4 am2 = *(const f32x4*)hp, am1 = *(const f32x4*)(hp + FFN_N), a0 = *(const f32x4*)h2, a1 = *(const f32x4*)(h2 + FFN_N);
+        const f32x4 bm2 = *(const f32x4*)(hp + FFN_H), bm1 = *(const f32x4*)(hp + FFN_N + FFN_H), b0 = *(const f32x4*)(h2 + FFN_H), b1 = *(const f32x4*)(h2 + FFN_N + FFN_H);
+        float o0[4], o1[4];
+#pragma unroll
+        for (int e = 0; e < 4; ++e) {
+            o0[e] = silu(wa[0][e] * am2[e] + wa[1][e] * am1[e] + wa[2][e] * a0[e] + ba[e]) * (wb[0][e] * bm2[e] + wb[1][e] * bm1[e] + wb[2][e] * b0[e] + bb[e]);
+            o1[e] = silu(wa[0][e] * am1[e] + wa[1][e] * a0[e] + wa[2][e] * a1[e] + ba[e]) * (wb[0][e] * bm1[e] + wb[1][e] * b0[e] + wb[2][e] * b1[e] + bb[e]);
+        }
+        u32x2 w; w.x = cvt_pk_bf16(o0[0], o0[1]); w.y = cvt_pk_bf16(o0[2], o0[3]); *(u32x2*)(ACT + (size_t)(pm * 256) * FFN_H + col) = w;
+        w.x = cvt_pk_bf16(o1[0], o1[1]); w.y = cvt_pk_bf16(o1[2], o1[3]); *(u32x2*)(ACT + (size_t)(pm * 256 + 1) * FFN_H + col) = w;
     }
 }
 
@@ -444,7 +495,7 @@
     }
 }
 
-__device__ __forceinline__ void conv_silu16(const bf16_t* hp, int t, const float* cw, float (&y)[16]) {
+__device__ __forceinline__ void conv_silu16(const bf16_t* hp, int t, const LAS float* cw, float (&y)[16]) {
 #pragma unroll
     for (int c = 0; c < 16; ++c) y[c] = 0.f;
 #pragma unroll
@@ -459,7 +510,7 @@
 #pragma unroll
               for (int c = 0; c < 8; ++c) x[8 + c] = t8[c]; }
 #pragma unroll
-            for (int q = 0; q < 4; ++q) { const f32x4 w = *(const f32x4*)(cw + j * 3072 + 4 * q);
+            for (int q = 0; q < 4; ++q) { const f32x4 w = *(const LAS f32x4*)(cw + j * 128 + 4 * q);
 #pragma unroll
                 for (int e = 0; e < 4; ++e) y[4 * q + e] += w[e] * x[4 * q + e]; }
         }
@@ -474,21 +525,27 @@
     s += __shfl_xor(s, 1); s += __shfl_xor(s, 2); s += __shfl_xor(s, 4);
     return s;
 }
-__device__ __forceinline__ void lds_store16(LAS unsigned char* p, const float (&y)[16]) {
-    u32x4 a, b; a.x = cvt_pk_bf16(y[0], y[1]); a.y = cvt_pk_bf16(y[2], y[3]); a.z = cvt_pk_bf16(y[4], y[5]); a.w = cvt_pk_bf16(y[6], y[7]);
+__device__ __forceinline__ void pack16(const float (&y)[16], u32x4& a, u32x4& b) {
+    a.x = cvt_pk_bf16(y[0], y[1]); a.y = cvt_pk_bf16(y[2], y[3]); a.z = cvt_pk_bf16(y[4], y[5]); a.w = cvt_pk_bf16(y[6], y[7]);
     b.x = cvt_pk_bf16(y[8], y[9]); b.y = cvt_pk_bf16(y[10], y[11]); b.z = cvt_pk_bf16(y[12], y[13]); b.w = cvt_pk_bf16(y[14], y[15]);
-    *(LAS u32x4*)p = a; *(LAS u32x4*)(p + 16) = b;
+}
+__device__ __forceinline__ void unpack16(const u32x4 a, const u32x4 b, float (&y)[16]) {
+    float t8[8]; unpack8(a, t8);
+#pragma unroll
+    for (int c = 0; c < 8; ++c) y[c] = t8[c];
+    unpack8(b, t8);
+#pragma unroll
+    for (int c = 0; c < 8; ++c) y[8 + c] = t8[c];
 }
 __device__ __forceinline__ bf16x8 lds_frag16(const LAS unsigned char* p) { return *(const LAS bf16x8*)p; }
 __device__ __forceinline__ bf16x8 lds_frag8x2(const LAS unsigned char* p0, const LAS unsigned char* p1) {
     const s16x4 a = *(const LAS s16x4*)p0, b = *(const LAS s16x4*)p1; return (bf16x8){a[0], a[1], a[2], a[3], b[0], b[1], b[2], b[3]};
 }
 
-constexpr int GA_GC = 0, GA_BT = 256, GA_Q = 512, GA_K = GA_Q + 64 * 272, GA_VB = GA_K + 64 * 272, GA_KBE = GA_VB + 128 * 144, GA_L = GA_KBE + 128 * 144, GA_T = GA_L + 64 * 64 * 4, GA_END = GA_T + 64 * 144;
-static_assert(GA_END <= 131072 && GA_L % 16 == 0 && GA_T % 16 == 0, "GDN phase A LDS map");
-constexpr int GB_GC = 0, GB_Q = 512, GB_W = GB_Q + 64 * 272, GB_KD = GB_W + 64 * 272, GB_UT = GB_KD + 128 * 144, GB_AT = GB_UT + 128 * 144, GB_O = GB_AT + 64 * 144, GB_END = GB_O + 64 * 528;
+constexpr int GA_GC = 0, GA_BT = 256, GA_CW = 512, GA_Q = GA_CW + 3 * 4 * 128 * 4, GA_K = GA_Q + 64 * 272, GA_LT = GA_K + 64 * 272, GA_END = GA_LT + 8 * 8192;
+static_assert(GA_END <= 131072 && GA_LT % 16 == 0, "GDN phase A LDS map");
+constexpr int GB_GC = 0, GB_BT = 256, GB_Q = 512, GB_KB = GB_Q + 64 * 272, GB_VB = GB_KB + 64 * 272, GB_KD = GB_VB + 64 * 272, GB_T = GB_KD + 128 * 144, GB_AT = GB_T + 64 * 144, GB_O = GB_AT + 64 * 144, GB_END = GB_O + 64 * 528;
 static_assert(GB_END <= 131072 && GB_O % 16 == 0, "GDN phase B LDS map");
-
 
 template <int I, int J> __device__ __forceinline__ void inv_row(float& s0, float& s1, const float lr, const float (&t)[64]) {
     if constexpr (J + 8 <= I) {
@@ -508,91 +565,80 @@
 template <int I0> __device__ __forceinline__ void inv_rows8(const LAS float* Lp, const float flane, float (&t)[64]) {
     float lr[8];
 #pragma unroll
-    for (int k = 0; k < 8; ++k) lr[k] = Lp[(I0 + k) * 64];
+    for (int k = 0; k < 8; ++k) lr[k] = Lp[((I0 + k) * (I0 + k - 1)) / 2];
 #define INV_ROW(k) { float s0 = 1.f - fminf(fabsf(flane - (float)(I0 + k)), 1.f), s1 = 0.f; inv_row<I0 + k, 0>(s0, s1, lr[k], t); t[I0 + k] = s0 + s1; }
     INV_ROW(0) INV_ROW(1) INV_ROW(2) INV_ROW(3) INV_ROW(4) INV_ROW(5) INV_ROW(6) INV_ROW(7)
 #undef INV_ROW
 }
 
-__device__ __forceinline__ void gdn_phase_a(const bf16_t* H, const float* G, const float* BETA, const float* convw  , bf16_t* UT, bf16_t* WN, bf16_t* ATT, LAS unsigned char* lds) {
+__device__ __forceinline__ void gdn_phase_a(bf16_t* H, const float* G, const float* BETA, const float* convw  , bf16_t* TG, bf16_t* ATT, LAS unsigned char* lds) {
     MK_IDS();
-    LAS float* gcs = (LAS float*)(lds + GA_GC); LAS float* bts = (LAS float*)(lds + GA_BT); LAS float* Ls = (LAS float*)(lds + GA_L);
-    for (int it = blockIdx.x; it < 256 * 32; it += gridDim.x) {
-        const int bh = it & 255, n = it >> 8, b = bh >> 3, h = bh & 7, m0 = b * T + n * 64;
-        if (wid == 0) { const float g = G[(size_t)(m0 + lane) * 8 + h]; float c = g;
-#pragma unroll
-            for (int o = 1; o < 64; o <<= 1) { const float t = __shfl_up(c, o); if (lane >= o) c += t; }
-            gcs[lane] = c; bts[lane] = BETA[(size_t)(m0 + lane) * 8 + h]; }
+    LAS float* gcs = (LAS float*)(lds + GA_GC); LAS float* bts = (LAS float*)(lds + GA_BT); LAS float* cwl = (LAS float*)(lds + GA_CW);
+    for (int bh = blockIdx.x; bh < 256; bh += gridDim.x) {
+        const int b = bh >> 3, h = bh & 7;
         __syncthreads();
-        {
-            const int r = tid >> 3, c0 = (tid & 7) * 16, t = n * 64 + r; const bf16_t* hp = H + (size_t)(m0 + r) * GDN_NMAIN + h * 128 + c0;
-            const float gcr = gcs[r], btr = bts[r], egc = __expf(gcr);
-            float y[16];
-            conv_silu16(hp, t, convw + h * 128 + c0, y);
-            { const float rinv = rsqrtf(sumsq16_8lanes(y) + RMS_EPS) * 0.08838834764831845f;
-#pragma unroll
-              for (int c = 0; c < 16; ++c) y[c] *= rinv; lds_store16(lds + GA_Q + r * 272 + c0 * 2, y); }
-            conv_silu16(hp + 1024, t, convw + 1024 + h * 128 + c0, y);
-            { const float rinv = rsqrtf(sumsq16_8lanes(y) + RMS_EPS);
-#pragma unroll
-              for (int c = 0; c < 16; ++c) y[c] *= rinv; lds_store16(lds + GA_K + r * 272 + c0 * 2, y);
-              const float sc = btr * egc;
-#pragma unroll
-              for (int c = 0; c < 16; ++c) *(LAS bf16_t*)(lds + GA_KBE + (c0 + c) * 144 + r * 2) = f2bf(y[c] * sc); }
-            conv_silu16(hp + 2048, t, convw + 2048 + h * 128 + c0, y);
-#pragma unroll
-            for (int c = 0; c < 16; ++c) *(LAS bf16_t*)(lds + GA_VB + (c0 + c) * 144 + r * 2) = f2bf(y[c] * btr);
-        }
+        for (int e = tid; e < 3 * 4 * 128; e += NTHR) { const int ten = e / 512, tap = (e >> 7) & 3, c = e & 127; cwl[e] = convw[tap * 3072 + ten * 1024 + h * 128 + c]; }
         __syncthreads();
-        {
-            const int which = wid >> 2, bi = (wid >> 1) & 1, bj = wid & 1, l31 = lane & 31, hi = lane >> 5;
-            f32x16 acc = {};
-            if (!(bi == 0 && bj == 1)) {
-                const LAS unsigned char* ap = lds + (which ? GA_Q : GA_K) + (32 * bi + l31) * 272 + hi * 16;
-                const LAS unsigned char* bp = lds + GA_K + (32 * bj + l31) * 272 + hi * 16;
-#pragma unroll
-                for (int ks = 0; ks < 8; ++ks) acc = __builtin_amdgcn_mfma_f32_32x32x16_bf16(lds_frag16(ap + ks * 32), lds_frag16(bp + ks * 32), acc, 0, 0, 0);
+        for (int sg = 3; sg >= 0; --sg) {
+            for (int k = 7; k >= 0; --k) {
+                const int n = sg * 8 + k, it = n * 256 + bh, m0 = b * T + n * 64;
+                if (wid == 0) { const float g = G[(size_t)(m0 + lane) * 8 + h]; float c = g;
+#pragma unroll
+                    for (int o = 1; o < 64; o <<= 1) { const float t = __shfl_up(c, o); if (lane >= o) c += t; }
+                    gcs[lane] = c; bts[lane] = BETA[(size_t)(m0 + lane) * 8 + h]; }
+                const int r = tid >> 3, c0 = (tid & 7) * 16, t = n * 64 + r; bf16_t* hp = H + (size_t)(m0 + r) * GDN_NMAIN + h * 128 + c0;
+                u32x4 st[6];
+                {   float y[16];
+                    conv_silu16(hp, t, cwl + c0, y);
+                    { const float rinv = rsqrtf(sumsq16_8lanes(y) + RMS_EPS) * 0.08838834764831845f;
+#pragma unroll
+                      for (int c = 0; c < 16; ++c) y[c] *= rinv; pack16(y, st[0], st[1]); }
+                    conv_silu16(hp + 1024, t, cwl + 512 + c0, y);
+                    { const float rinv = rsqrtf(sumsq16_8lanes(y) + RMS_EPS);
+#pragma unroll
+                      for (int c = 0; c < 16; ++c) y[c] *= rinv; pack16(y, st[2], st[3]); }
+                    conv_silu16(hp + 2048, t, cwl + 1024 + c0, y);
+                    pack16(y, st[4], st[5]);
+                    *(LAS u32x4*)(lds + GA_Q + r * 272 + c0 * 2) = st[0]; *(LAS u32x4*)(lds + GA_Q + r * 272 + c0 * 2 + 16) = st[1];
+                    *(LAS u32x4*)(lds + GA_K + r * 272 + c0 * 2) = st[2]; *(LAS u32x4*)(lds + GA_K + r * 272 + c0 * 2 + 16) = st[3];
+                }
+                __syncthreads();
+                *(u32x4*)hp = st[0]; *(u32x4*)(hp + 8) = st[1]; *(u32x4*)(hp + 1024) = st[2]; *(u32x4*)(hp + 1024 + 8) = st[3]; *(u32x4*)(hp + 2048) = st[4]; *(u32x4*)(hp + 2048 + 8) = st[5];
+                {
+                    const int which = wid >> 2, bi = (wid >> 1) & 1, bj = wid & 1, l31 = lane & 31, hi = lane >> 5;
+                    LAS float* Lt = (LAS float*)(lds + GA_LT + k * 8192);
+                    f32x16 acc = {};
+                    if (!(bi == 0 && bj == 1)) {
+                        const LAS unsigned char* ap = lds + (which ? GA_Q : GA_K) + (32 * bi + l31) * 272 + hi * 16;
+                        const LAS unsigned char* bp = lds + GA_K + (32 * bj + l31) * 272 + hi * 16;
+#pragma unroll
+                        for (int ks = 0; ks < 8; ++ks) acc = __builtin_amdgcn_mfma_f32_32x32x16_bf16(lds_frag16(ap + ks * 32), lds_frag16(bp + ks * 32), acc, 0, 0, 0);
+                    }
+                    const int j = 32 * bj + l31; const float gcj = gcs[j];
+#pragma unroll
+                    for (int rr = 0; rr < 16; ++rr) { const int i = 32 * bi + crow(rr, hi); const float dec = __expf(fminf(gcs[i] - gcj, 0.f));
+                        if (which == 0) { if (i > j) Lt[(i * (i - 1)) / 2 + j] = bts[i] * acc[rr] * dec; }
+                        else ATT[((size_t)it * 64 + i) * 64 + j] = f2bf((i >= j) ? acc[rr] * dec : 0.f); }
+                }
+                __syncthreads();
             }
-            const int j = 32 * bj + l31; const float gcj = gcs[j];
-#pragma unroll
-            for (int r = 0; r < 16; ++r) { const int i = 32 * bi + crow(r, hi); const float dec = __expf(fminf(gcs[i] - gcj, 0.f));
-                if (which == 0) Ls[i * 64 + j] = (i > j) ? bts[i] * acc[r] * dec : 0.f;
-                else ATT[((size_t)it * 64 + i) * 64 + j] = f2bf((i >= j) ? acc[r] * dec : 0.f); }
-        }
-        __syncthreads();
-        if (wid == 0) {
-            float t[64]; const float flane = (float)lane;
-            const LAS float* Lp = Ls + lane; asm volatile("" : "+v"(Lp));
-            LAS unsigned char* Tp = lds + GA_T + lane * 2; asm volatile("" : "+v"(Tp));
-            inv_rows8<0>(Lp, flane, t); inv_rows8<8>(Lp, flane, t); inv_rows8<16>(Lp, flane, t); inv_rows8<24>(Lp, flane, t);
-            inv_rows8<32>(Lp, flane, t); inv_rows8<40>(Lp, flane, t); inv_rows8<48>(Lp, flane, t); inv_rows8<56>(Lp, flane, t);
-#pragma unroll
-            for (int i = 0; i < 64; ++i) *(LAS bf16_t*)(Tp + i * 144) = f2bf(t[i]);
-        }
-        __syncthreads();
-        {
-            const int bi = wid >> 2, fb = wid & 3, l31 = lane & 31, hi = lane >> 5, nks = bi ? 4 : 2;
-            f32x16 au = {}, aw = {};
-            const LAS unsigned char* tp = lds + GA_T + (32 * bi + l31) * 144 + hi * 16;
-            const LAS unsigned char* vp = lds + GA_VB + (32 * fb + l31) * 144 + hi * 16;
-            const LAS unsigned char* kp = lds + GA_KBE + (32 * fb + l31) * 144 + hi * 16;
-            for (int ks = 0; ks < nks; ++ks) { const bf16x8 tf = lds_frag16(tp + ks * 32);
-                au = __builtin_amdgcn_mfma_f32_32x32x16_bf16(tf, lds_frag16(vp + ks * 32), au, 0, 0, 0);
-                aw = __builtin_amdgcn_mfma_f32_32x32x16_bf16(lds_frag16(kp + ks * 32), tf, aw, 0, 0, 0); }
-            bf16_t* up = UT + ((size_t)it * 128 + 32 * fb + l31) * 64 + 32 * bi + 4 * hi;
-            bf16_t* wp = WN + ((size_t)it * 64 + 32 * bi + l31) * 128 + 32 * fb + 4 * hi;
-#pragma unroll
-            for (int g = 0; g < 4; ++g) { u32x2 a, w; a.x = cvt_pk_bf16(au[4 * g], au[4 * g + 1]); a.y = cvt_pk_bf16(au[4 * g + 2], au[4 * g + 3]);
-                w.x = cvt_pk_bf16(-aw[4 * g], -aw[4 * g + 1]); w.y = cvt_pk_bf16(-aw[4 * g + 2], -aw[4 * g + 3]);
-                *(u32x2*)(up + 8 * g) = a; *(u32x2*)(wp + 8 * g) = w; }
-        }
-        __syncthreads();
-    }
-}
-
-__device__ __forceinline__ void gdn_phase_b(bf16_t* H, const float* G, const float* convw, const float* normw  , const bf16_t* UT, const bf16_t* WN, const bf16_t* ATT, LAS unsigned char* lds) {
+            {
+                float t[64]; const float flane = (float)lane;
+                const LAS float* Lp = (const LAS float*)(lds + GA_LT + wid * 8192) + lane; asm volatile("" : "+v"(Lp));
+                inv_rows8<0>(Lp, flane, t); inv_rows8<8>(Lp, flane, t); inv_rows8<16>(Lp, flane, t); inv_rows8<24>(Lp, flane, t);
+                inv_rows8<32>(Lp, flane, t); inv_rows8<40>(Lp, flane, t); inv_rows8<48>(Lp, flane, t); inv_rows8<56>(Lp, flane, t);
+                bf16_t* tp = TG + (size_t)((sg * 8 + wid) * 256 + bh) * 4096 + lane;
+#pragma unroll
+                for (int i = 0; i < 64; ++i) tp[i * 64] = f2bf(t[i]);
+            }
+        }
+    }
+    __syncthreads();
+}
+
+__device__ __forceinline__ void gdn_phase_b(bf16_t* H, const float* G, const float* BETA, const float* normw  , const bf16_t* TG, const bf16_t* ATT, LAS unsigned char* lds) {
     MK_IDS();
-    LAS float* gcs = (LAS float*)(lds + GB_GC);
+    LAS float* gcs = (LAS float*)(lds + GB_GC); LAS float* bts = (LAS float*)(lds + GB_BT);
     const int n16 = lane & 15, q4 = lane >> 4;
     for (int bh = blockIdx.x; bh < 256; bh += gridDim.x) {
         const int b = bh >> 3, h = bh & 7;
@@ -601,30 +647,34 @@
         for (int s = 0; s < 8; ++s) S[s] = (f32x4){0.f, 0.f, 0.f, 0.f};
         for (int n = 0; n < 32; ++n) {
             const int it = n * 256 + bh, m0 = b * T + n * 64;
+            const int r = tid >> 3, c0 = (tid & 7) * 16; bf16_t* hp = H + (size_t)(m0 + r) * GDN_NMAIN + h * 128 + c0;
+            const u32x4 q0 = *(const u32x4*)hp, q1 = *(const u32x4*)(hp + 8), k0 = *(const u32x4*)(hp + 1024), k1 = *(const u32x4*)(hp + 1024 + 8), v0 = *(const u32x4*)(hp + 2048), v1 = *(const u32x4*)(hp + 2048 + 8);
+            const u32x4 tt = ((const u32x4*)(TG + (size_t)it * 4096))[tid], aa = ((const u32x4*)(ATT + (size_t)it * 4096))[tid];
             if (wid == 0) { float c = G[(size_t)(m0 + lane) * 8 + h];
 #pragma unroll
                 for (int o = 1; o < 64; o <<= 1) { const float t = __shfl_up(c, o); if (lane >= o) c += t; }
-                gcs[lane] = c; }
+                gcs[lane] = c; bts[lane] = BETA[(size_t)(m0 + lane) * 8 + h]; }
             __syncthreads();
             const float glast = gcs[63];
-            {
-                const int r = tid >> 3, c0 = (tid & 7) * 16, t = n * 64 + r; const bf16_t* hp = H + (size_t)(m0 + r) * GDN_NMAIN + h * 128 + c0;
-                const float gcr = gcs[r];
-                float y[16];
-                conv_silu16(hp, t, convw + h * 128 + c0, y);
-                { const float sc = rsqrtf(sumsq16_8lanes(y) + RMS_EPS) * 0.08838834764831845f * __expf(gcr);
-#pragma unroll
-                  for (int c = 0; c < 16; ++c) y[c] *= sc; lds_store16(lds + GB_Q + r * 272 + c0 * 2, y); }
-                conv_silu16(hp + 1024, t, convw + 1024 + h * 128 + c0, y);
-                { const float sc = rsqrtf(sumsq16_8lanes(y) + RMS_EPS) * __expf(glast - gcr);
-#pragma unroll
-                  for (int c = 0; c < 16; ++c) *(LAS bf16_t*)(lds + GB_KD + (c0 + c) * 144 + r * 2) = f2bf(y[c] * sc); }
-                const u32x4* wsrc = (const u32x4*)(WN + (size_t)it * 8192); const u32x4* usrc = (const u32x4*)(UT + (size_t)it * 8192); const u32x4* asrc = (const u32x4*)(ATT + (size_t)it * 4096);
-#pragma unroll
-                for (int i = 0; i < 2; ++i) { const int ci = tid + 512 * i;
-                    *(LAS u32x4*)(lds + GB_W + (ci >> 4) * 272 + (ci & 15) * 16) = wsrc[ci];
-                    *(LAS u32x4*)(lds + GB_UT + (ci >> 3) * 144 + (ci & 7) * 16) = usrc[ci]; }
-                *(LAS u32x4*)(lds + GB_AT + (tid >> 3) * 144 + (tid & 7) * 16) = asrc[tid];
+            {   const float gcr = gcs[r], btr = bts[r], eg = __expf(gcr), ekd = __expf(glast - gcr);
+                float y[16]; u32x4 a, bq;
+                unpack16(q0, q1, y);
+#pragma unroll
+                for (int c = 0; c < 16; ++c) y[c] *= eg;
+                pack16(y, a, bq); *(LAS u32x4*)(lds + GB_Q + r * 272 + c0 * 2) = a; *(LAS u32x4*)(lds + GB_Q + r * 272 + c0 * 2 + 16) = bq;
+                unpack16(k0, k1, y);
+#pragma unroll
+                for (int c = 0; c < 16; ++c) *(LAS bf16_t*)(lds + GB_KD + (c0 + c) * 144 + r * 2) = f2bf(y[c] * ekd);
+                { const float sc = btr * eg;
+#pragma unroll
+                  for (int c = 0; c < 16; ++c) y[c] *= sc; }
+                pack16(y, a, bq); *(LAS u32x4*)(lds + GB_KB + r * 272 + c0 * 2) = a; *(LAS u32x4*)(lds + GB_KB + r * 272 + c0 * 2 + 16) = bq;
+                unpack16(v0, v1, y);
+#pragma unroll
+                for (int c = 0; c < 16; ++c) y[c] *= btr;
+                pack16(y, a, bq); *(LAS u32x4*)(lds + GB_VB + r * 272 + c0 * 2) = a; *(LAS u32x4*)(lds + GB_VB + r * 272 + c0 * 2 + 16) = bq;
+                *(LAS u32x4*)(lds + GB_T + (tid >> 3) * 144 + (tid & 7) * 16) = tt;
+                *(LAS u32x4*)(lds + GB_AT + (tid >> 3) * 144 + (tid & 7) * 16) = aa;
             }
             __syncthreads();
             {
@@ -632,15 +682,25 @@
 #pragma unroll
                 for (int ks = 0; ks < 4; ++ks) { u32x4 w; w.x = cvt_pk_bf16(S[2 * ks][0], S[2 * ks][1]); w.y = cvt_pk_bf16(S[2 * ks][2], S[2 * ks][3]);
                     w.z = cvt_pk_bf16(S[2 * ks + 1][0], S[2 * ks + 1][1]); w.w = cvt_pk_bf16(S[2 * ks + 1][2], S[2 * ks + 1][3]); Sf[ks] = __builtin_bit_cast(bf16x8, w); }
+                f32x4 rr[4];
+#pragma unroll
+                for (int mt = 0; mt < 4; ++mt) {
+                    const LAS unsigned char* vp = lds + GB_VB + (16 * mt + 4 * q4) * 272 + (16 * wid + n16) * 2;
+                    rr[mt] = (f32x4){-bf2f(*(const LAS bf16_t*)vp), -bf2f(*(const LAS bf16_t*)(vp + 272)), -bf2f(*(const LAS bf16_t*)(vp + 544)), -bf2f(*(const LAS bf16_t*)(vp + 816))};
+                    const LAS unsigned char* ap = lds + GB_KB + (16 * mt + n16) * 272 + 8 * q4;
+#pragma unroll
+                    for (int ks = 0; ks < 4; ++ks) rr[mt] = __builtin_amdgcn_mfma_f32_16x16x32_bf16(lds_frag8x2(ap + ks * 64, ap + ks * 64 + 32), Sf[ks], rr[mt], 0, 0, 0);
+                }
+                bf16x8 Rf[2];
+#pragma unroll
+                for (int kt = 0; kt < 2; ++kt) { u32x4 w; w.x = cvt_pk_bf16(-rr[2 * kt][0], -rr[2 * kt][1]); w.y = cvt_pk_bf16(-rr[2 * kt][2], -rr[2 * kt][3]);
+                    w.z = cvt_pk_bf16(-rr[2 * kt + 1][0], -rr[2 * kt + 1][1]); w.w = cvt_pk_bf16(-rr[2 * kt + 1][2], -rr[2 * kt + 1][3]); Rf[kt] = __builtin_bit_cast(bf16x8, w); }
                 f32x4 vn[4];
 #pragma unroll
-                for (int mt = 0; mt < 4; ++mt) {
-                    const s16x4 u4 = *(const LAS s16x4*)(lds + GB_UT + (16 * wid + n16) * 144 + (16 * mt + 4 * q4) * 2);
-                    vn[mt] = (f32x4){bf2f((unsigned short)u4[0]), bf2f((unsigned short)u4[1]), bf2f((unsigned short)u4[2]), bf2f((unsigned short)u4[3])};
-                    const LAS unsigned char* ap = lds + GB_W + (16 * mt + n16) * 272 + 8 * q4;
-#pragma unroll
-                    for (int ks = 0; ks < 4; ++ks) vn[mt] = __builtin_amdgcn_mfma_f32_16x16x32_bf16(lds_frag8x2(ap + ks * 64, ap + ks * 64 + 32), Sf[ks], vn[mt], 0, 0, 0);
-                }
+                for (int mt = 0; mt < 4; ++mt) { vn[mt] = (f32x4){0.f, 0.f, 0.f, 0.f};
+                    const LAS unsigned char* tp = lds + GB_T + (16 * mt + n16) * 144 + 8 * q4;
+#pragma unroll
+                    for (int kt = 0; kt < 2; ++kt) if (kt == 0 || mt >= 2) vn[mt] = __builtin_amdgcn_mfma_f32_16x16x32_bf16(lds_frag8x2(tp + kt * 64, tp + kt * 64 + 32), Rf[kt], vn[mt], 0, 0, 0); }
                 bf16x8 Vf[2];
 #pragma unroll
                 for (int kt = 0; kt < 2; ++kt) { u32x4 w; w.x = cvt_pk_bf16(vn[2 * kt][0], vn[2 * kt][1]); w.y = cvt_pk_bf16(vn[2 * kt][2], vn[2 * kt][3]);
@@ -666,24 +726,15 @@
             }
             __syncthreads();
             {
-                const int r = tid >> 3, c0 = (tid & 7) * 16;
                 float o[16];
 #pragma unroll
                 for (int q = 0; q < 4; ++q) { const f32x4 v = *(const LAS f32x4*)(lds + GB_O + r * 528 + (c0 + 4 * q) * 4); o[4 * q] = v[0]; o[4 * q + 1] = v[1]; o[4 * q + 2] = v[2]; o[4 * q + 3] = v[3]; }
                 const float rstd = rsqrtf(sumsq16_8lanes(o) * (1.f / 128.f) + RMS_EPS);
-                bf16_t* hp = H + (size_t)(m0 + r) * GDN_NMAIN + h * 128 + c0;
-                float gt[16];
-                { float t8[8]; unpack8(*(const u32x4*)(hp + 3072), t8);
-#pragma unroll
-                  for (int c = 0; c < 8; ++c) gt[c] = t8[c];
-                  unpack8(*(const u32x4*)(hp + 3072 + 8), t8);
-#pragma unroll
-                  for (int c = 0; c < 8; ++c) gt[8 + c] = t8[c]; }
+                float gt[16]; unpack16(*(const u32x4*)(hp + 3072), *(const u32x4*)(hp + 3072 + 8), gt);
                 float res[16];
 #pragma unroll
                 for (int c = 0; c < 16; ++c) res[c] = o[c] * rstd * normw[c0 + c] * silu(gt[c]);
-                u32x4 a, bq; a.x = cvt_pk_bf16(res[0], res[1]); a.y = cvt_pk_bf16(res[2], res[3]); a.z = cvt_pk_bf16(res[4], res[5]); a.w = cvt_pk_bf16(res[6], res[7]);
-                bq.x = cvt_pk_bf16(res[8], res[9]); bq.y = cvt_pk_bf16(res[10], res[11]); bq.z = cvt_pk_bf16(res[12], res[13]); bq.w = cvt_pk_bf16(res[14], res[15]);
+                u32x4 a, bq; pack16(res, a, bq);
                 *(u32x4*)(hp + 2048) = a; *(u32x4*)(hp + 2048 + 8) = bq;
             }
         }
@@ -864,11 +915,11 @@
 #endif
             xcd_barrier(xbar);
 #ifndef NO_GA
-            REPS(2) gdn_phase_a(Hb, Gb, BETAb, p.in[3] + (size_t)j * 4 * 3072, (bf16_t*)(ws + WS_UT), (bf16_t*)(ws + WS_WN), (bf16_t*)(ws + WS_XN), lds);
+            gdn_phase_a(Hb, Gb, BETAb, p.in[3] + (size_t)j * 4 * 3072, (bf16_t*)(ws + WS_XN) + (size_t)32 * 1024 * 1024, (bf16_t*)(ws + WS_XN), lds);
 #endif
             xcd_barrier(xbar);
 #ifndef NO_GB
-            REPS(6) gdn_phase_b(Hb, Gb, p.in[3] + (size_t)j * 4 * 3072, p.in[6] + j * 128, (const bf16_t*)(ws + WS_UT), (const bf16_t*)(ws + WS_WN), (const bf16_t*)(ws + WS_XN), lds);
+            gdn_phase_b(Hb, Gb, BETAb, p.in[6] + j * 128, (const bf16_t*)(ws + WS_XN) + (size_t)32 * 1024 * 1024, (const bf16_t*)(ws + WS_XN), lds);
 #endif
             xcd_barrier(xbar);
             {   pg8::Gemm g{Hb + 2048, (const bf16_t*)(wsw + W_GWOUT) + (size_t)j * 1024 * 1024, M, D, D, GDN_NMAIN}; pg8::StaticOrder S; S.init(M, D, G, (int)blockIdx.x);
@@ -897,19 +948,18 @@
         ln_phase(p.out, XN, p.in[19] + layer * D, p.in[20] + layer * D);
 #endif
         xcd_barrier(xbar);
-        for (int half = 0; half < 2; ++half) {
-            bf16_t* ACT = (bf16_t*)(ws + WS_ACT);
-            {   pg8::Gemm g{XN + (size_t)half * MH * D, (const bf16_t*)(wsw + W_FUP) + (size_t)layer * 5632 * 1024, MH, FFN_N, D, D}; pg8::StaticOrder S; S.init(MH, FFN_N, G, (int)blockIdx.x);
-                pg8::EpiBf16 E{Hb, FFN_N};
-                REPS(1) PH_GEMMB pg8::gemm_phase<pg8::EpiBf16, pg8::StaticOrder, true, true, D, D>(lds, g, S, E); }
+        {
+            bf16_t* ACT = (bf16_t*)(ws + WS_ACT); float* HALO = (float*)(ws + WS_HALO); float* HALO2 = (float*)(ws + WS_HALO2);
+            const float* fcw = p.in[16] + (size_t)layer * 3 * FFN_N; const float* fcb = p.in[17] + (size_t)layer * FFN_N;
+            {   pg8::Gemm g{XN, (const bf16_t*)(wsw + W_FUP) + (size_t)layer * 5632 * 1024, M, FFN_N, D, D}; pg8::StaticOrder S; S.init(M, FFN_N, G, (int)blockIdx.x);
+                pg8::EpiFfnAct E{ACT, fcw, fcb, HALO, HALO2, (LAS float*)(lds + 131072 + 2048)};
+                pg8::gemm_phase<pg8::EpiFfnAct, pg8::StaticOrder, true, true, D, D>(lds, g, S, E); }
             xcd_barrier(xbar);
-#ifndef NO_ACT
-            REPS(4) ffn_act_phase(Hb, ACT, p.in[16] + (size_t)layer * 3 * FFN_N, p.in[17] + (size_t)layer * FFN_N);
-#endif
+            ffn_fixup_phase(ACT, HALO, HALO2, fcw, fcb);
             xcd_barrier(xbar);
-            {   pg8::Gemm g{ACT, (const bf16_t*)(wsw + W_FDOWN) + (size_t)layer * 1024 * 2816, MH, D, FFN_H, FFN_H}; pg8::StaticOrder S; S.init(MH, D, G, (int)blockIdx.x);
-                pg8::EpiResid E{p.out + (size_t)half * MH * D, p.out + (size_t)half * MH * D, D, ALPHA};
-                PH_GEMMR pg8::gemm_phase<pg8::EpiResid, pg8::StaticOrder, true, true, FFN_H, FFN_H>(lds, g, S, E); }
+            {   pg8::Gemm g{ACT, (const bf16_t*)(wsw + W_FDOWN) + (size_t)layer * 1024 * 2816, M, D, FFN_H, FFN_H}; pg8::StaticOrder S; S.init(M, D, G, (int)blockIdx.x);
+                pg8::EpiResid E{p.out, p.out, D, ALPHA};
+                pg8::gemm_phase<pg8::EpiResid, pg8::StaticOrder, true, true, FFN_H, FFN_H>(lds, g, S, E); }
         }
         xcd_barrier(xbar);
 #ifndef NO_LN
```

Result: faster. 12.74 ms (-11.7%).
